# Kernel optimization log

Hardware: AMD Instinct MI355X
Metric: run time of the kernel (lower is better)

The kernel has to match this reference:

```python
"""Two layers of a hybrid autoregressive decoder trunk.

Each layer:
  h  = RMSNorm(x)
  P  = h @ W_in   (one combined projection; columns partitioned among all head groups + branch gates)
  A  = RWKV-7 time mixing (8 heads x 64, data-dependent decay, delta-rule vector state, value residual)
  B  = stick-breaking attention (8 heads x 64, QK-norm, no positional encoding, strictly causal)
  M  = cross-attention into 256 memory tokens (4 heads x 128, QK-norm)
  x += (sum_b sigmoid(G_b) * (branch_b @ W_br[b])) @ W_out
  x += ConvFFN(RMSNorm(x))   (up-proj -> causal depthwise conv width 3 -> SwiGLU -> down-proj)

Inputs:  x (BATCH, SEQ, D_MODEL), mem (BATCH, 256, D_MODEL), stacked per-layer parameters.
Output:  (BATCH, SEQ, D_MODEL).
"""
import jax, jax.numpy as jnp
from jax import lax
import numpy as np

D_MODEL = 1024
BATCH = 8
SEQ = 2048
DEPTH = 2

RWKV_HEADS = 8
RWKV_HD = 64
RWKV_W = RWKV_HEADS * RWKV_HD
DECAY_LORA = 64
ICLR_LORA = 64
VRES_LORA = 32
GATE_LORA = 128
LNX_EPS = 64e-5
SB_HEADS = 8
SB_HD = 64
SB_W = SB_HEADS * SB_HD
SB_BLOCK = 128
MEM_LEN = 256
MEM_HEADS = 4
MEM_HD = 128
MEM_W = MEM_HEADS * MEM_HD
N_BRANCH = 3
BRANCH_W = 512
D_FF = 2816
CONV_W = 3
NORM_EPS = 1e-6

RWKV_SPLITS = (RWKV_W, RWKV_W, RWKV_W, DECAY_LORA, ICLR_LORA, GATE_LORA)
RWKV_COLS = sum(RWKV_SPLITS)
IN_COLS = RWKV_COLS + 3 * SB_W + MEM_W + N_BRANCH * D_MODEL


def rms_norm(x, g, eps=NORM_EPS):
    xf = x.astype(jnp.float32)
    y = xf * lax.rsqrt(jnp.mean(xf * xf, axis=-1, keepdims=True) + eps)
    return (y * g.astype(jnp.float32)).astype(x.dtype)


def split_heads(t, h, d):
    return t.reshape(t.shape[:-1] + (h, d))


def token_shift(p, mu):
    prev = jnp.pad(p, ((0, 0), (1, 0), (0, 0)))[:, :-1]
    return p + (prev - p) * mu


def rwkv7_recurrence(r, decay, k, v, kk, a):
    b, t, h, n = r.shape
    xs = tuple(jnp.moveaxis(z, 1, 0) for z in (r, decay, k, v, kk, a))

    def step(S, inp):
        r_t, w_t, k_t, v_t, kk_t, a_t = inp
        sa = jnp.einsum('bhij,bhj->bhi', S, -kk_t)
        S = (S * w_t[:, :, None, :]
             + sa[..., None] * (kk_t * a_t)[:, :, None, :]
             + v_t[..., None] * k_t[:, :, None, :])
        y_t = jnp.einsum('bhij,bhj->bhi', S, r_t)
        return S, y_t

    S0 = jnp.zeros((b, h, n, n), jnp.float32)
    _, ys = lax.scan(step, S0, xs)
    return jnp.moveaxis(ys, 0, 1)


def rwkv7_branch(p, mu, w0, w2, a0, a2, g2, k_k, k_a, r_k, lnx_g, lnx_b, v_first, vres):
    dt = p.dtype
    p = token_shift(p, mu)
    idx = list(np.cumsum(RWKV_SPLITS)[:-1])
    r, k, v, wl, al, gl = jnp.split(p, idx, axis=-1)
    f32 = jnp.float32
    w = -jax.nn.softplus(-(w0 + jnp.tanh(wl) @ w2).astype(f32)) - 0.5
    decay = jnp.exp(-jnp.exp(w))
    a = jax.nn.sigmoid((a0 + al @ a2).astype(f32))
    g = jax.nn.sigmoid(gl) @ g2
    if vres is None:
        v_first = v
    else:
        v0, v1, v2 = vres
        v = v + (v_first - v) * jax.nn.sigmoid(v0 + (v @ v1) @ v2)
    kk = split_heads((k * k_k).astype(f32), RWKV_HEADS, RWKV_HD)
    kk = kk / jnp.maximum(jnp.sqrt(jnp.sum(kk * kk, axis=-1, keepdims=True)), 1e-12)
    k = k.astype(f32) * (1.0 + (a - 1.0) * k_a.astype(f32))
    rh = split_heads(r.astype(f32), RWKV_HEADS, RWKV_HD)
    kh = split_heads(k, RWKV_HEADS, RWKV_HD)
    vh = split_heads(v.astype(f32), RWKV_HEADS, RWKV_HD)
    ah = split_heads(a, RWKV_HEADS, RWKV_HD)
    dh = split_heads(decay, RWKV_HEADS, RWKV_HD)
    y = rwkv7_recurrence(rh, dh, kh, vh, kk, ah)
    mean = jnp.mean(y, axis=-1, keepdims=True)
    var = jnp.mean(jnp.square(y - mean), axis=-1, keepdims=True)
    y = (y - mean) * lax.rsqrt(var + LNX_EPS)
    y = y.reshape(y.shape[:2] + (RWKV_W,)) * lnx_g.astype(f32) + lnx_b.astype(f32)
    bonus = jnp.sum(rh * kh * r_k.astype(f32), axis=-1, keepdims=True) * vh
    y = (y + bonus.reshape(y.shape)) * g.astype(f32)
    return y.astype(dt), v_first


def stick_breaking_attention(q, k, v):
    t_len = q.shape[2]
    scale = SB_HD ** -0.5
    outs = []
    for blk in range(t_len // SB_BLOCK):
        start = blk * SB_BLOCK
        end = start + SB_BLOCK
        qb = q[:, :, start:end]
        kb = k[:, :, :end]
        vb = v[:, :, :end]
        z = jnp.einsum('bhqd,bhkd->bhqk', qb, kb).astype(jnp.float32) * scale
        t_idx = start + jnp.arange(SB_BLOCK)
        s_idx = jnp.arange(end)
        mask = s_idx[None, :] < t_idx[:, None]
        log_1mb = jnp.where(mask, jax.nn.log_sigmoid(-z), 0.0)
        log_between = lax.cumsum(log_1mb, axis=3, reverse=True) - log_1mb
        attn = jnp.where(mask, jnp.exp(jax.nn.log_sigmoid(z) + log_between), 0.0)
        outs.append(jnp.einsum('bhqk,bhkd->bhqd', attn.astype(v.dtype), vb))
    return jnp.concatenate(outs, axis=2)


def stick_breaking_branch(p, q_g, k_g):
    b, t, _ = p.shape
    q, k, v = jnp.split(p, 3, axis=-1)
    q = rms_norm(split_heads(q, SB_HEADS, SB_HD), q_g).transpose(0, 2, 1, 3)
    k = rms_norm(split_heads(k, SB_HEADS, SB_HD), k_g).transpose(0, 2, 1, 3)
    v = split_heads(v, SB_HEADS, SB_HD).transpose(0, 2, 1, 3)
    o = stick_breaking_attention(q, k, v)
    return o.transpose(0, 2, 1, 3).reshape(b, t, SB_W)


def memory_branch(q, mem, mem_g, w_kv, q_g, k_g):
    b, t, _ = q.shape
    kv = rms_norm(mem, mem_g) @ w_kv
    mk, mv = jnp.split(kv, 2, axis=-1)
    qh = rms_norm(split_heads(q, MEM_HEADS, MEM_HD), q_g)
    kh = rms_norm(split_heads(mk, MEM_HEADS, MEM_HD), k_g)
    vh = split_heads(mv, MEM_HEADS, MEM_HD)
    s = jnp.einsum('bthd,bmhd->bhtm', qh, kh).astype(jnp.float32) * (MEM_HD ** -0.5)
    pr = jax.nn.softmax(s, axis=-1).astype(vh.dtype)
    o = jnp.einsum('bhtm,bmhd->bthd', pr, vh)
    return o.reshape(b, t, MEM_W)


def conv_ffn(x, g, w_up, conv_w, conv_b, w_down):
    h = rms_norm(x, g) @ w_up
    t = h.shape[1]
    hp = jnp.pad(h, ((0, 0), (CONV_W - 1, 0), (0, 0)))
    acc = conv_b + hp[:, 0:t] * conv_w[0]
    for i in range(1, CONV_W):
        acc = acc + hp[:, i:i + t] * conv_w[i]
    gate, val = jnp.split(acc, 2, axis=-1)
    return (jax.nn.silu(gate) * val) @ w_down


def setup_inputs(seed: int = 0) -> dict:
    key = jax.random.key(seed)
    ks = jax.random.split(key, 40)
    f32 = jnp.float32
    nrm = lambda k, s, sc: jax.random.normal(k, s, f32) * sc
    gain = lambda k, s: 1.0 + 0.05 * jax.random.normal(k, s, f32)
    L = DEPTH
    return {
        "x": nrm(ks[0], (BATCH, SEQ, D_MODEL), 1.0),
        "mem": nrm(ks[1], (BATCH, MEM_LEN, D_MODEL), 1.0),
        "norm1_g": gain(ks[2], (L, D_MODEL)),
        "w_in": nrm(ks[3], (L, D_MODEL, IN_COLS), D_MODEL ** -0.5),
        "shift_mu": jax.random.uniform(ks[4], (L, RWKV_COLS), f32, 0.0, 1.0),
        "decay_w0": jax.random.uniform(ks[5], (L, RWKV_W), f32, -6.0, 1.0),
        "decay_w2": nrm(ks[6], (L, DECAY_LORA, RWKV_W), 0.5 * DECAY_LORA ** -0.5),
        "iclr_a0": nrm(ks[7], (L, RWKV_W), 0.1),
        "iclr_a2": nrm(ks[8], (L, ICLR_LORA, RWKV_W), ICLR_LORA ** -0.5),
        "gate_g2": nrm(ks[9], (L, GATE_LORA, RWKV_W), GATE_LORA ** -0.5),
        "k_k": 0.85 + 0.05 * jax.random.normal(ks[10], (L, RWKV_W), f32),
        "k_a": gain(ks[11], (L, RWKV_W)),
        "r_k": nrm(ks[12], (L, RWKV_HEADS, RWKV_HD), 0.1),
        "lnx_g": gain(ks[13], (L, RWKV_W)),
        "lnx_b": nrm(ks[14], (L, RWKV_W), 0.02),
        "vres_v0": 1.0 + 0.1 * jax.random.normal(ks[15], (L - 1, RWKV_W), f32),
        "vres_v1": nrm(ks[16], (L - 1, RWKV_W, VRES_LORA), RWKV_W ** -0.5),
        "vres_v2": nrm(ks[17], (L - 1, VRES_LORA, RWKV_W), VRES_LORA ** -0.5),
        "sb_q_norm_g": gain(ks[18], (L, SB_HD)),
        "sb_k_norm_g": gain(ks[19], (L, SB_HD)),
        "mem_norm_g": gain(ks[20], (L, D_MODEL)),
        "w_mem_kv": nrm(ks[21], (L, D_MODEL, 2 * MEM_W), D_MODEL ** -0.5),
        "mem_q_norm_g": gain(ks[22], (L, MEM_HD)),
        "mem_k_norm_g": gain(ks[23], (L, MEM_HD)),
        "w_branch": nrm(ks[24], (L, N_BRANCH, BRANCH_W, D_MODEL), BRANCH_W ** -0.5),
        "w_out": nrm(ks[25], (L, D_MODEL, D_MODEL), D_MODEL ** -0.5),
        "norm2_g": gain(ks[26], (L, D_MODEL)),
        "w_up": nrm(ks[27], (L, D_MODEL, 2 * D_FF), D_MODEL ** -0.5),
        "conv_w": nrm(ks[28], (L, CONV_W, 2 * D_FF), CONV_W ** -0.5),
        "conv_b": nrm(ks[29], (L, 2 * D_FF), 0.02),
        "w_down": nrm(ks[30], (L, D_FF, D_MODEL), D_FF ** -0.5),
    }


def reference(x, mem, norm1_g, w_in, shift_mu, decay_w0, decay_w2, iclr_a0, iclr_a2, gate_g2,
              k_k, k_a, r_k, lnx_g, lnx_b, vres_v0, vres_v1, vres_v2, sb_q_norm_g, sb_k_norm_g,
              mem_norm_g, w_mem_kv, mem_q_norm_g, mem_k_norm_g, w_branch, w_out, norm2_g,
              w_up, conv_w, conv_b, w_down):
    b, t, _ = x.shape
    cut = [RWKV_COLS, RWKV_COLS + 3 * SB_W, RWKV_COLS + 3 * SB_W + MEM_W]
    v_first = None
    for l in range(DEPTH):
        h = rms_norm(x, norm1_g[l])
        proj = h @ w_in[l]
        p_rwkv, p_sb, q_mem, gate_logits = jnp.split(proj, cut, axis=-1)
        vres = None if l == 0 else (vres_v0[l - 1], vres_v1[l - 1], vres_v2[l - 1])
        y_a, v_first = rwkv7_branch(p_rwkv, shift_mu[l], decay_w0[l], decay_w2[l], iclr_a0[l],
                                    iclr_a2[l], gate_g2[l], k_k[l], k_a[l], r_k[l], lnx_g[l],
                                    lnx_b[l], v_first, vres)
        y_b = stick_breaking_branch(p_sb, sb_q_norm_g[l], sb_k_norm_g[l])
        y_m = memory_branch(q_mem, mem, mem_norm_g[l], w_mem_kv[l], mem_q_norm_g[l], mem_k_norm_g[l])
        ys = jnp.stack([y_a, y_b.astype(y_a.dtype), y_m.astype(y_a.dtype)], axis=2)
        branch_out = jnp.einsum('btnc,ncd->btnd', ys, w_branch[l])
        gates = jax.nn.sigmoid(gate_logits.reshape(b, t, N_BRANCH, D_MODEL))
        merged = jnp.sum(gates * branch_out, axis=2)
        x = x + merged @ w_out[l]
        x = x + conv_ffn(x, norm2_g[l], w_up[l], conv_w[l], conv_b[l], w_down[l])
    return x
```

## Files before the change

kernel.hip:

```cpp
#include <hip/hip_runtime.h>
#include <hip/hip_cooperative_groups.h>
#include <cstdint>
#include <cstdio>

typedef unsigned short bf16;
typedef _Float16 f16;

constexpr int BATCH = 8, SEQ = 2048, D = 1024, M = BATCH * SEQ;
constexpr int RW = 512, NH = 8, HD = 64;
constexpr int RWKV_COLS = 1792, IN_COLS = 6912;
constexpr int MEM_LEN = 256, MEM_ROWS = BATCH * MEM_LEN;
constexpr int DFF = 2816, DFF2 = 5632;
constexpr float NORM_EPS = 1e-6f, LNX_EPS = 64e-5f;

constexpr size_t MiB = 1u << 20;
constexpr size_t WS_CTL = 37 * MiB + MiB / 4;
constexpr size_t WS_WINT = 1 * MiB;
constexpr size_t WS_WUPT = WS_WINT + 13 * MiB + MiB / 2;
constexpr size_t WS_WDNT = WS_WUPT + 11 * MiB;
constexpr size_t WS_WBRT = WS_WDNT + 5 * MiB + MiB / 2;
constexpr size_t WS_WOUTT = WS_WBRT + 3 * MiB;
constexpr size_t WS_WLORA = WS_WOUTT + 2 * MiB;
constexpr size_t WS_V1T = WS_WLORA + 3 * MiB / 4;
constexpr size_t WS_V2T = WS_V1T + MiB / 4;
constexpr size_t WS_VFIRST = 38 * MiB;
constexpr size_t WS_XBA = 54 * MiB;
constexpr size_t WS_KVMEM = 86 * MiB;
constexpr size_t WS_SSQ = 94 * MiB;
constexpr size_t WS_NRM = 95 * MiB;
constexpr size_t WS_SSQM = WS_NRM + MiB / 2;
constexpr size_t WS_R = 96 * MiB;
constexpr size_t SLOT = 16 * MiB;
#define RS(i) (WS_R + (size_t)(i) * SLOT)
static_assert(WS_V2T + MiB / 4 == WS_CTL && WS_CTL + 65536 <= WS_VFIRST, "weights region");
static_assert(RS(10) <= 256 * MiB, "ws");

__device__ __forceinline__ int opaque_tid() { int t = threadIdx.x; asm volatile("" : "+v"(t)); return t; }
__device__ __forceinline__ float bf2f(bf16 v) { return __uint_as_float((unsigned)v << 16); }
__device__ __forceinline__ bf16 f2bf(float f) { unsigned u = __float_as_uint(f); return (bf16)((u + 0x7fffu + ((u >> 16) & 1u)) >> 16); }
__device__ __forceinline__ float sigmoidf_(float x) { return 1.f / (1.f + __expf(-x)); }
__device__ __forceinline__ float softplusf_(float x) { return fmaxf(x, 0.f) + log1pf(__expf(-fabsf(x))); }
__device__ __forceinline__ float shfl_xor_t(float v, int m) { return __builtin_bit_cast(float, __builtin_amdgcn_ds_bpermute((int)(((threadIdx.x & 63u) ^ (unsigned)m) << 2), __builtin_bit_cast(int, v))); }
__device__ __forceinline__ float wave_sum(float v) {
#pragma unroll
    for (int o = 1; o < 64; o <<= 1) v += shfl_xor_t(v, o);
    return v;
}
__device__ __forceinline__ float wave_max(float v) {
#pragma unroll
    for (int o = 1; o < 64; o <<= 1) v = fmaxf(v, shfl_xor_t(v, o));
    return v;
}
__device__ __forceinline__ float rstd_of(const float* ssq, int r) {
    const float4* p = (const float4*)(ssq + 16 * (size_t)r);
    const float4 a = p[0], b = p[1], c = p[2], d = p[3];
    const float s = (((a.x + a.y) + (a.z + a.w)) + ((b.x + b.y) + (b.z + b.w))) + (((c.x + c.y) + (c.z + c.w)) + ((d.x + d.y) + (d.z + d.w)));
    return rsqrtf(s * (1.f / 1024.f) + NORM_EPS);
}

namespace pg8 {
#define PG8_LAS __attribute__((address_space(3)))
typedef unsigned short bf16_t;
typedef short bf16x8 __attribute__((ext_vector_type(8)));
typedef float f32x4 __attribute__((ext_vector_type(4)));
typedef unsigned u32x4 __attribute__((ext_vector_type(4)));
typedef unsigned u32x2 __attribute__((ext_vector_type(2)));
constexpr int BM = 256, BK = 64, HALF = 128, HTB = HALF * BK * 2, STAGE_BYTES = 8 * HTB, NXCD = 8, WGM = 8;

__host__ __device__ __forceinline__ int lds_byte(int r, int c) { const int st = (r >> 4) * 2 + (c >> 5), rr = r & 15, cc = c & 31, ob = rr * 64 + cc * 2; return st * 1024 + (ob ^ (((ob >> 9) & 1) << 5)); }
__host__ __device__ __forceinline__ void stage_rc(int b, int& R, int& C) { const int st = b / 1024, sb = b % 1024, swz = sb ^ (((sb >> 9) & 1) << 5); R = (st >> 1) * 16 + swz / 64; C = (st & 1) * 32 + (swz % 64) / 2; }
__host__ __device__ __forceinline__ int perm32(int rho) { const int n = rho >> 4, i = rho & 15; return 8 * (i >> 2) + 4 * n + (i & 3); }

struct Unit { int pm, pn; };
struct Gemm { const bf16_t* A; const bf16_t* A1; const bf16_t* A2; const bf16_t* Bt; };

template <int NM, int NN> struct StaticOrderT {
    int G, c;
    __device__ __forceinline__ bool next(int i, Unit& u) const {
        constexpr int nwg = NM * NN;
        const int L = i * G + c; if (c < 0 || L >= nwg) return false;
        int wgid = L; { constexpr int q = nwg / NXCD, r = nwg % NXCD; const int xcd = wgid % NXCD, off = wgid / NXCD; wgid = (xcd < r ? xcd * (q + 1) : r * (q + 1) + (xcd - r) * q) + off; }
        constexpr int nig = WGM * NN; const int gid = wgid / nig, fm = gid * WGM, gsz = (NM - fm) < WGM ? (NM - fm) : WGM;
        u.pm = fm + ((wgid % nig) % gsz); u.pn = (wgid % nig) / gsz; return true;
    }
};

typedef float f32x2k __attribute__((ext_vector_type(2))); typedef __bf16 bf16x2k __attribute__((ext_vector_type(2)));
__device__ __forceinline__ unsigned cvt_pk_bf16(float lo, float hi) { f32x2k v = {lo, hi}; bf16x2k b = __builtin_convertvector(v, bf16x2k); return __builtin_bit_cast(unsigned, b); }

template <class Epi, bool ALIGN_EPI, int M_, int N_, int K_, int LDA_, int SEGT_>
__device__ __forceinline__ void gemm_phase(PG8_LAS unsigned char* lds, const Gemm g, int G_, int c_, const Epi& E) {
    const StaticOrderT<M_ / BM, N_ / BM> S{G_, c_};
    const int tid = opaque_tid(), wid = __builtin_amdgcn_readfirstlane(tid >> 6), lane = tid & 63, wr = wid >> 2, wc = wid & 3, fr = lane & 15, fq = lane >> 4;
    constexpr int K = K_, nt = K / BK, lda = LDA_, segt = SEGT_;
    unsigned voffA[2], voffB[2];
#pragma unroll
    for (int i = 0; i < 2; ++i) { int R, C; stage_rc(tid * 16 + i * 8192, R, C); const int Rb = Epi::PERM ? ((R & ~31) + perm32(R & 31)) : R;
        voffA[i] = (unsigned)(R * lda + C) * 2u; voffB[i] = (unsigned)(Rb * K + C) * 2u; }
    constexpr size_t kstep = (size_t)(BK * 2);
    constexpr size_t hstepA = (size_t)HALF * lda * 2, hstepB = (size_t)HALF * K * 2;
    constexpr size_t tstepA = 2 * hstepA, tstepB = 2 * hstepB;
    const unsigned ldsw = (unsigned)wid * 1024u;
    const int aoff = lds_byte(wr * 64 + fr, fq * 8), boff = lds_byte(wc * 32 + fr, fq * 8);
    auto atile = [&](int pm, int t) -> const char* { if constexpr (segt >= nt) { return (const char*)g.A + (size_t)pm * tstepA + (size_t)t * kstep; }
        else { const int s = t / segt; const bf16_t* b = (s == 0) ? g.A : ((s == 1) ? g.A1 : g.A2); return (const char*)b + (size_t)pm * tstepA + (size_t)(t - s * segt) * kstep; } };
#define PG8_SA(b, h) (((b) * 2 + (h)) * HTB)
#define PG8_SB(b, h) ((4 + (b) * 2 + (h)) * HTB)
#define PG8_STAGE(bufoff, gbase, voff) do { _Pragma("unroll") for (int _i = 0; _i < 2; ++_i) \
        __builtin_amdgcn_global_load_lds((const unsigned*)((const char*)(gbase) + (voff)[_i]), (PG8_LAS unsigned*)(lds + (bufoff) + ldsw + _i * 8192), 16, 0, 0); } while (0)
#define PG8_LDA(dst, b, h) do { _Pragma("unroll") for (int m = 0; m < 4; ++m) _Pragma("unroll") for (int k = 0; k < 2; ++k) dst[m][k] = *(const PG8_LAS bf16x8*)(lds + PG8_SA(b, h) + aoff + m * 2048 + k * 1024); } while (0)
#define PG8_LDB(dst, b, h) do { _Pragma("unroll") for (int n = 0; n < 2; ++n) _Pragma("unroll") for (int k = 0; k < 2; ++k) dst[n][k] = *(const PG8_LAS bf16x8*)(lds + PG8_SB(b, h) + boff + n * 2048 + k * 1024); } while (0)
#define PG8_MMA(ai, bj, At, Bt) do { __builtin_amdgcn_s_setprio(1); _Pragma("unroll") for (int m = 0; m < 4; ++m) _Pragma("unroll") for (int n = 0; n < 2; ++n) _Pragma("unroll") for (int k = 0; k < 2; ++k) \
        acc[ai][bj][m][n] = __builtin_amdgcn_mfma_f32_16x16x32_bf16(Bt[n][k], At[m][k], acc[ai][bj][m][n], 0, 0, 0); __builtin_amdgcn_s_setprio(0); } while (0)
#define PG8_WAIT_V(n) asm volatile("s_waitcnt vmcnt(" #n ")" ::: "memory")
#define PG8_WAIT_L(n) asm volatile("s_waitcnt lgkmcnt(" #n ")" ::: "memory")
#define PG8_BAR __builtin_amdgcn_s_barrier()
#define PG8_SCHED __builtin_amdgcn_sched_barrier(0)
    Unit cur, nxt; int ui = 0;
    if (!S.next(0, cur)) return;
    f32x4 acc[2][2][4][2];
#pragma unroll
    for (int a = 0; a < 2; ++a)
#pragma unroll
        for (int b = 0; b < 2; ++b)
#pragma unroll
            for (int m = 0; m < 4; ++m)
#pragma unroll
                for (int n = 0; n < 2; ++n) acc[a][b][m][n] = (f32x4){0.f, 0.f, 0.f, 0.f};
    bf16x8 At[4][2], B0[2][2], B1[2][2];
    const char* cB = (const char*)g.Bt + (size_t)cur.pn * tstepB;
    {
        const char* cA0 = atile(cur.pm, 0); const char* cA1 = atile(cur.pm, 1);
        PG8_STAGE(PG8_SB(0, 0), cB, voffB); PG8_STAGE(PG8_SB(0, 1), cB + hstepB, voffB); PG8_STAGE(PG8_SA(0, 0), cA0, voffA); PG8_STAGE(PG8_SA(0, 1), cA0 + hstepA, voffA);
        if (wr == 1) PG8_BAR;
        PG8_WAIT_V(2); PG8_BAR;
        PG8_STAGE(PG8_SB(1, 0), cB + kstep, voffB); PG8_STAGE(PG8_SA(1, 0), cA1, voffA); PG8_STAGE(PG8_SB(1, 1), cB + hstepB + kstep, voffB);
        PG8_WAIT_V(6); PG8_BAR;
    }
    for (;;) {
        const bool has_next = S.next(ui + 1, nxt);
        const int npm = has_next ? nxt.pm : cur.pm;
        const char* nB = has_next ? (const char*)g.Bt + (size_t)nxt.pn * tstepB : cB;
#pragma unroll 1
        for (int t = 0; t < nt; t += 2) {
            const bool last = (t == nt - 2);
            if constexpr (Epi::HAS_HOOK) E.khook(acc, cur, t, wr, wc, fr, fq);
            const char* a1 = atile(cur.pm, t + 1);
            const char* a2 = last ? atile(npm, 0) : atile(cur.pm, t + 2); const char* b2 = last ? nB : cB + (size_t)(t + 2) * kstep;
            const char* a3 = last ? atile(npm, 1) : atile(cur.pm, t + 3); const char* b3 = b2 + kstep;
            PG8_LDB(B0, 0, 0); PG8_LDB(B1, 0, 1); PG8_SCHED; PG8_LDA(At, 0, 0); PG8_STAGE(PG8_SA(1, 1), a1 + hstepA, voffA);
            PG8_WAIT_V(8); PG8_WAIT_L(0); PG8_BAR; PG8_MMA(0, 0, At, B0); PG8_MMA(0, 1, At, B1); PG8_BAR; PG8_SCHED;
            PG8_LDA(At, 0, 1); PG8_STAGE(PG8_SB(0, 0), b2, voffB); PG8_STAGE(PG8_SB(0, 1), b2 + hstepB, voffB); PG8_STAGE(PG8_SA(0, 0), a2, voffA);
            PG8_WAIT_V(8); PG8_WAIT_L(0); PG8_BAR; PG8_MMA(1, 0, At, B0); PG8_MMA(1, 1, At, B1); PG8_BAR; PG8_SCHED;
            PG8_LDB(B0, 1, 0); PG8_LDB(B1, 1, 1); PG8_SCHED; PG8_LDA(At, 1, 0); PG8_STAGE(PG8_SA(0, 1), a2 + hstepA, voffA);
            PG8_WAIT_V(8); PG8_WAIT_L(0); PG8_BAR; PG8_MMA(0, 0, At, B0); PG8_MMA(0, 1, At, B1); PG8_BAR; PG8_SCHED;
            PG8_LDA(At, 1, 1); PG8_STAGE(PG8_SB(1, 0), b3, voffB); PG8_STAGE(PG8_SB(1, 1), b3 + hstepB, voffB); PG8_STAGE(PG8_SA(1, 0), a3, voffA);
            PG8_WAIT_V(8); PG8_WAIT_L(0); PG8_BAR; PG8_MMA(1, 0, At, B0); PG8_MMA(1, 1, At, B1); PG8_BAR; PG8_SCHED;
        }
        if constexpr (ALIGN_EPI) { if (wr == 0) PG8_BAR; }
        E(acc, cur, wr, wc, fr, fq);
        if (!has_next) break;
#pragma unroll
        for (int a = 0; a < 2; ++a)
#pragma unroll
            for (int b = 0; b < 2; ++b)
#pragma unroll
                for (int m = 0; m < 4; ++m)
#pragma unroll
                    for (int n = 0; n < 2; ++n) acc[a][b][m][n] = (f32x4){0.f, 0.f, 0.f, 0.f};
        cur = nxt; cB = nB; ++ui;
        if constexpr (ALIGN_EPI) { if (wr == 1) PG8_BAR; }
    }
    PG8_WAIT_V(0);
    if constexpr (!ALIGN_EPI) { if (wr == 0) PG8_BAR; }
    PG8_BAR;
#undef PG8_SA
#undef PG8_SB
#undef PG8_STAGE
#undef PG8_LDA
#undef PG8_LDB
#undef PG8_MMA
#undef PG8_WAIT_V
#undef PG8_WAIT_L
#undef PG8_BAR
#undef PG8_SCHED
}

__device__ __forceinline__ void rstd8(const float* ssq, int row0, int fq, float (&rs)[2][4]) {
    f32x4 p[2][4];
#pragma unroll
    for (int ai = 0; ai < 2; ++ai)
#pragma unroll
        for (int m = 0; m < 4; ++m) p[ai][m] = *(const f32x4*)(ssq + 16 * (size_t)(row0 + ai * HALF + m * 16) + 4 * fq);
#pragma unroll
    for (int ai = 0; ai < 2; ++ai)
#pragma unroll
        for (int m = 0; m < 4; ++m) { float t = (p[ai][m][0] + p[ai][m][1]) + (p[ai][m][2] + p[ai][m][3]); t += shfl_xor_t(t, 16); t += shfl_xor_t(t, 32); rs[ai][m] = rsqrtf(t * (1.f / 1024.f) + 1e-6f); }
    asm volatile("" ::: "memory");
}
__device__ __forceinline__ void rstd4(const float* ssq, int row0, int fq, float (&rs)[4]) {
    f32x4 p[4];
#pragma unroll
    for (int m = 0; m < 4; ++m) p[m] = *(const f32x4*)(ssq + 16 * (size_t)(row0 + m * 16) + 4 * fq);
#pragma unroll
    for (int m = 0; m < 4; ++m) { float t = (p[m][0] + p[m][1]) + (p[m][2] + p[m][3]); t += shfl_xor_t(t, 16); t += shfl_xor_t(t, 32); rs[m] = rsqrtf(t * (1.f / 1024.f) + 1e-6f); }
    asm volatile("" ::: "memory");
}
__device__ __forceinline__ float rstd16(const float* ssq, int r) {
    const f32x4* p = (const f32x4*)(ssq + 16 * (size_t)r);
    const f32x4 a = p[0], b = p[1], c = p[2], d = p[3];
    const float s = (((a[0] + a[1]) + (a[2] + a[3])) + ((b[0] + b[1]) + (b[2] + b[3]))) + (((c[0] + c[1]) + (c[2] + c[3])) + ((d[0] + d[1]) + (d[2] + d[3])));
    return rsqrtf(s * (1.f / 1024.f) + 1e-6f);
}
__device__ __forceinline__ float bfl(unsigned w) { return __uint_as_float(w << 16); }
__device__ __forceinline__ float bfh(unsigned w) { return __uint_as_float(w & 0xffff0000u); }
__device__ __forceinline__ float sigm(float x) { return __builtin_amdgcn_rcpf(1.f + __expf(-x)); }

struct EpiRowScale {
    static constexpr bool PERM = true, HAS_HOOK = false;
    bf16_t* O; const float* ssq; int ldc; int act;
    __device__ __forceinline__ void operator()(const f32x4 (&acc)[2][2][4][2], const Unit& u, int wr, int wc, int fr, int fq) const {
        const int row0 = u.pm * BM + wr * 64 + fr, col0 = u.pn * BM + wc * 32 + 8 * fq;
        float rs8[2][4];
        if (ssq) rstd8(ssq, row0, fq, rs8);
#pragma unroll
        for (int ai = 0; ai < 2; ++ai)
#pragma unroll
            for (int m = 0; m < 4; ++m) { const int r = row0 + ai * HALF + m * 16; const float rs = ssq ? rs8[ai][m] : 1.f; bf16_t* rowp = O + (size_t)r * ldc + col0;
#pragma unroll
                for (int bj = 0; bj < 2; ++bj) { f32x4 v0 = acc[ai][bj][m][0] * rs, v1 = acc[ai][bj][m][1] * rs;
                    if (act == 1) {
#pragma unroll
                        for (int i = 0; i < 4; ++i) { v0[i] = sigm(v0[i]); v1[i] = sigm(v1[i]); } }
                    u32x4 w; w.x = cvt_pk_bf16(v0[0], v0[1]); w.y = cvt_pk_bf16(v0[2], v0[3]); w.z = cvt_pk_bf16(v1[0], v1[1]); w.w = cvt_pk_bf16(v1[2], v1[3]);
                    *(u32x4*)(rowp + bj * HALF) = w; } }
    }
};
__device__ __forceinline__ unsigned pk_f16(float lo, float hi) { const _Float16 a = (_Float16)lo, b = (_Float16)hi; return (unsigned)__builtin_bit_cast(unsigned short, a) | ((unsigned)__builtin_bit_cast(unsigned short, b) << 16); }
struct EpiLora {
    static constexpr bool PERM = true, HAS_HOOK = false;
    unsigned short* base; const float* w0; const float* a0;
    __device__ __forceinline__ void operator()(const f32x4 (&acc)[2][2][4][2], const Unit& u, int wr, int wc, int fr, int fq) const {
        const int kind = u.pn >> 1;
        const int row0 = u.pm * BM + wr * 64 + fr, col0 = (u.pn & 1) * BM + wc * 32 + 8 * fq;
        unsigned short* O = base + (size_t)kind * ((size_t)16384 * 512);
        f32x4 bv[2][2];
#pragma unroll
        for (int bj = 0; bj < 2; ++bj)
#pragma unroll
            for (int n = 0; n < 2; ++n) { const f32x4 b0 = *(const f32x4*)(w0 + col0 + bj * HALF + 4 * n), b1 = *(const f32x4*)(a0 + col0 + bj * HALF + 4 * n);
                bv[bj][n] = (kind == 0) ? b0 : ((kind == 1) ? b1 : (f32x4){0.f, 0.f, 0.f, 0.f}); }
#pragma unroll
        for (int ai = 0; ai < 2; ++ai)
#pragma unroll
            for (int m = 0; m < 4; ++m) { unsigned short* rowp = O + (size_t)(row0 + ai * HALF + m * 16) * 512 + col0;
#pragma unroll
                for (int bj = 0; bj < 2; ++bj) { float o[8];
#pragma unroll
                    for (int i = 0; i < 8; ++i) o[i] = acc[ai][bj][m][i >> 2][i & 3] + bv[bj][i >> 2][i & 3];
                    u32x4 w;
                    if (kind == 0) {
#pragma unroll
                        for (int i = 0; i < 8; ++i) o[i] = -0.60653066f * __builtin_amdgcn_rcpf(1.f + __expf(-o[i]));
                        w.x = pk_f16(o[0], o[1]); w.y = pk_f16(o[2], o[3]); w.z = pk_f16(o[4], o[5]); w.w = pk_f16(o[6], o[7]);
                    } else {
                        if (kind == 1) {
#pragma unroll
                            for (int i = 0; i < 8; ++i) o[i] = sigm(o[i]); }
                        w.x = cvt_pk_bf16(o[0], o[1]); w.y = cvt_pk_bf16(o[2], o[3]); w.z = cvt_pk_bf16(o[4], o[5]); w.w = cvt_pk_bf16(o[6], o[7]);
                    }
                    *(u32x4*)(rowp + bj * HALF) = w; } }
    }
};
struct EpiVres {
    static constexpr bool PERM = true, HAS_HOOK = false;
    const bf16_t* v; const bf16_t* vf; const float* v0; bf16_t* O;
    __device__ __forceinline__ void operator()(const f32x4 (&acc)[2][2][4][2], const Unit& u, int wr, int wc, int fr, int fq) const {
        const int row0 = u.pm * BM + wr * 64 + fr, col0 = u.pn * BM + wc * 32 + 8 * fq;
#pragma unroll
        for (int ai = 0; ai < 2; ++ai)
#pragma unroll
            for (int m = 0; m < 4; ++m) { const size_t off = (size_t)(row0 + ai * HALF + m * 16) * 512 + col0;
#pragma unroll
                for (int bj = 0; bj < 2; ++bj) {
                    const u32x4 vv = *(const u32x4*)(v + off + bj * HALF), ff = *(const u32x4*)(vf + off + bj * HALF);
                    const f32x4 b0 = *(const f32x4*)(v0 + col0 + bj * HALF), b1 = *(const f32x4*)(v0 + col0 + bj * HALF + 4);
                    float o[8];
#pragma unroll
                    for (int i = 0; i < 8; ++i) { const unsigned vw = vv[i >> 1], fw = ff[i >> 1]; const float x = (i & 1) ? bfh(vw) : bfl(vw), f = (i & 1) ? bfh(fw) : bfl(fw);
                        const float z = ((i < 4) ? b0[i & 3] : b1[i & 3]) + acc[ai][bj][m][i >> 2][i & 3]; o[i] = x + (f - x) * sigm(z); }
                    u32x4 w; w.x = cvt_pk_bf16(o[0], o[1]); w.y = cvt_pk_bf16(o[2], o[3]); w.z = cvt_pk_bf16(o[4], o[5]); w.w = cvt_pk_bf16(o[6], o[7]);
                    *(u32x4*)(O + off + bj * HALF) = w; } }
    }
};
template <bool XIN_BF16, bool WRITE_F32> struct EpiResidual {
    static constexpr bool PERM = true, HAS_HOOK = false;
    const float* xin; const bf16_t* xinb; float* xout; bf16_t* xb; float* ssq;
    __device__ __forceinline__ void operator()(const f32x4 (&acc)[2][2][4][2], const Unit& u, int wr, int wc, int fr, int fq) const {
        const int row0 = u.pm * BM + wr * 64 + fr, col0 = u.pn * BM + wc * 32 + 8 * fq;
#pragma unroll
        for (int ai = 0; ai < 2; ++ai) {
            u32x4 xi[4][2]; f32x4 xf[4][2][2];
#pragma unroll
            for (int m = 0; m < 4; ++m)
#pragma unroll
                for (int bj = 0; bj < 2; ++bj) { const size_t o = (size_t)(row0 + ai * HALF + m * 16) * 1024 + col0 + bj * HALF;
                    if constexpr (XIN_BF16) xi[m][bj] = *(const u32x4*)(xinb + o);
                    else { xf[m][bj][0] = *(const f32x4*)(xin + o); xf[m][bj][1] = *(const f32x4*)(xin + o + 4); } }
            asm volatile("" ::: "memory");
#pragma unroll
            for (int m = 0; m < 4; ++m) { const int r = row0 + ai * HALF + m * 16; float s = 0.f;
#pragma unroll
                for (int bj = 0; bj < 2; ++bj) { const size_t o = (size_t)r * 1024 + col0 + bj * HALF;
                    f32x4 x0, x1;
                    if constexpr (XIN_BF16) { const u32x4 wv = xi[m][bj]; x0 = (f32x4){bfl(wv.x), bfh(wv.x), bfl(wv.y), bfh(wv.y)} + acc[ai][bj][m][0]; x1 = (f32x4){bfl(wv.z), bfh(wv.z), bfl(wv.w), bfh(wv.w)} + acc[ai][bj][m][1]; }
                    else { x0 = xf[m][bj][0] + acc[ai][bj][m][0]; x1 = xf[m][bj][1] + acc[ai][bj][m][1]; }
                    if constexpr (WRITE_F32) { *(f32x4*)(xout + o) = x0; *(f32x4*)(xout + o + 4) = x1; }
                    else {
                        s += ((x0[0] * x0[0] + x0[1] * x0[1]) + (x0[2] * x0[2] + x0[3] * x0[3])) + ((x1[0] * x1[0] + x1[1] * x1[1]) + (x1[2] * x1[2] + x1[3] * x1[3]));
                        u32x4 w; w.x = cvt_pk_bf16(x0[0], x0[1]); w.y = cvt_pk_bf16(x0[2], x0[3]); w.z = cvt_pk_bf16(x1[0], x1[1]); w.w = cvt_pk_bf16(x1[2], x1[3]); *(u32x4*)(xb + o) = w; } }
                if constexpr (!WRITE_F32) { s += shfl_xor_t(s, 16); s += shfl_xor_t(s, 32);
                    if (fq == 0) ssq[(size_t)r * 16 + u.pn * 4 + wc] = s; } }
        }
    }
};
__device__ __forceinline__ size_t gate_chunk(int pm, int pnG, int wave, int i, int lane) { return ((((size_t)pm * 12 + pnG) * 8 + wave) * 16 + i) * 512 + (size_t)lane * 8; }
struct EpiGatesFrag {
    static constexpr bool PERM = true, HAS_HOOK = false;
    bf16_t* O; const float* ssq;
    __device__ __forceinline__ void operator()(const f32x4 (&acc)[2][2][4][2], const Unit& u, int wr, int wc, int fr, int fq) const {
        const int row0 = u.pm * BM + wr * 64 + fr, wave = wr * 4 + wc, lane = fq * 16 + fr;
        float rs8[2][4];
        rstd8(ssq, row0, fq, rs8);
#pragma unroll
        for (int ai = 0; ai < 2; ++ai)
#pragma unroll
            for (int m = 0; m < 4; ++m) { const float rs = rs8[ai][m];
#pragma unroll
                for (int bj = 0; bj < 2; ++bj) { f32x4 v0 = acc[ai][bj][m][0] * rs, v1 = acc[ai][bj][m][1] * rs;
#pragma unroll
                    for (int i = 0; i < 4; ++i) { v0[i] = __expf(-fmaxf(v0[i], -60.f)); v1[i] = __expf(-fmaxf(v1[i], -60.f)); }
                    u32x4 w; w.x = cvt_pk_bf16(v0[0], v0[1]); w.y = cvt_pk_bf16(v0[2], v0[3]); w.z = cvt_pk_bf16(v1[0], v1[1]); w.w = cvt_pk_bf16(v1[2], v1[3]);
                    *(u32x4*)(O + gate_chunk(u.pm, u.pn, wave, (ai * 4 + m) * 2 + bj, lane)) = w; } }
    }
};
struct EpiGated {
    static constexpr bool PERM = true, HAS_HOOK = true;
    const bf16_t* gates; bf16_t* O;
    __device__ __forceinline__ void khook(f32x4 (&acc)[2][2][4][2], const Unit& u, int t, int wr, int wc, int fr, int fq) const {
        if (t != 8 && t != 16) return;
        const int b = (t >> 3) - 1, wave = wr * 4 + wc, lane = fq * 16 + fr;
#pragma unroll
        for (int ai = 0; ai < 2; ++ai)
#pragma unroll
            for (int mp = 0; mp < 2; ++mp) {
                u32x4 w0[2][2], w1[2][2];
#pragma unroll
                for (int mm = 0; mm < 2; ++mm)
#pragma unroll
                    for (int bj = 0; bj < 2; ++bj) { const int i = (ai * 4 + 2 * mp + mm) * 2 + bj;
                        w0[mm][bj] = *(const u32x4*)(gates + gate_chunk(u.pm, b * 4 + u.pn, wave, i, lane)); w1[mm][bj] = *(const u32x4*)(gates + gate_chunk(u.pm, (b + 1) * 4 + u.pn, wave, i, lane)); }
                asm volatile("" ::: "memory");
#pragma unroll
                for (int mm = 0; mm < 2; ++mm)
#pragma unroll
                    for (int bj = 0; bj < 2; ++bj) { const int m = 2 * mp + mm;
#pragma unroll
                        for (int n = 0; n < 2; ++n) { const unsigned a0 = n ? w0[mm][bj].z : w0[mm][bj].x, a1 = n ? w0[mm][bj].w : w0[mm][bj].y, c0 = n ? w1[mm][bj].z : w1[mm][bj].x, c1 = n ? w1[mm][bj].w : w1[mm][bj].y;
                            f32x4 r;
                            r[0] = (1.f + bfl(c0)) * __builtin_amdgcn_rcpf(1.f + bfl(a0)); r[1] = (1.f + bfh(c0)) * __builtin_amdgcn_rcpf(1.f + bfh(a0));
                            r[2] = (1.f + bfl(c1)) * __builtin_amdgcn_rcpf(1.f + bfl(a1)); r[3] = (1.f + bfh(c1)) * __builtin_amdgcn_rcpf(1.f + bfh(a1));
                            acc[ai][bj][m][n] *= r; } }
                asm volatile("" ::: "memory");
            }
    }
    __device__ __forceinline__ void operator()(const f32x4 (&acc)[2][2][4][2], const Unit& u, int wr, int wc, int fr, int fq) const {
        const int row0 = u.pm * BM + wr * 64 + fr, col0 = u.pn * BM + wc * 32 + 8 * fq, wave = wr * 4 + wc, lane = fq * 16 + fr;
#pragma unroll
        for (int ai = 0; ai < 2; ++ai) {
            u32x4 w2[4][2];
#pragma unroll
            for (int m = 0; m < 4; ++m)
#pragma unroll
                for (int bj = 0; bj < 2; ++bj) w2[m][bj] = *(const u32x4*)(gates + gate_chunk(u.pm, 8 + u.pn, wave, (ai * 4 + m) * 2 + bj, lane));
            asm volatile("" ::: "memory");
#pragma unroll
            for (int m = 0; m < 4; ++m) { const int r = row0 + ai * HALF + m * 16;
#pragma unroll
                for (int bj = 0; bj < 2; ++bj) { const u32x4 g2 = w2[m][bj];
                    const f32x4 a0 = acc[ai][bj][m][0], a1 = acc[ai][bj][m][1];
                    u32x4 w; w.x = cvt_pk_bf16(a0[0] * __builtin_amdgcn_rcpf(1.f + bfl(g2.x)), a0[1] * __builtin_amdgcn_rcpf(1.f + bfh(g2.x))); w.y = cvt_pk_bf16(a0[2] * __builtin_amdgcn_rcpf(1.f + bfl(g2.y)), a0[3] * __builtin_amdgcn_rcpf(1.f + bfh(g2.y)));
                    w.z = cvt_pk_bf16(a1[0] * __builtin_amdgcn_rcpf(1.f + bfl(g2.z)), a1[1] * __builtin_amdgcn_rcpf(1.f + bfh(g2.z))); w.w = cvt_pk_bf16(a1[2] * __builtin_amdgcn_rcpf(1.f + bfl(g2.w)), a1[3] * __builtin_amdgcn_rcpf(1.f + bfh(g2.w)));
                    *(u32x4*)(O + (size_t)r * 1024 + col0 + bj * HALF) = w; } }
        }
    }
};
template <int N> __device__ __forceinline__ float ror16(float v) { return __builtin_bit_cast(float, __builtin_amdgcn_update_dpp(0, __builtin_bit_cast(int, v), 0x120 + N, 0xf, 0xf, false)); }
__device__ __forceinline__ float silu_mul(float g, float v) { return g * __builtin_amdgcn_rcpf(1.f + __expf(-g)) * v; }
struct EpiConv {
    static constexpr bool PERM = true, HAS_HOOK = false;
    const float* ssq; const float* cw; const float* cb; bf16_t* U; float* side;
    __device__ __forceinline__ void operator()(const f32x4 (&acc)[2][2][4][2], const Unit& u, int wr, int wc, int fr, int fq) const {
        const int ch0 = u.pn * 128 + wc * 32 + 8 * fq;
        float rsa[4], rsb[4];
        rstd4(ssq, u.pm * BM + wr * 64 + fr, fq, rsa); rstd4(ssq, u.pm * BM + HALF + wr * 64 + fr, fq, rsb);
#pragma unroll
        for (int n = 0; n < 2; ++n) {
            const int ch = ch0 + 4 * n;
            const f32x4 g0 = *(const f32x4*)(cw + ch), g1 = *(const f32x4*)(cw + 5632 + ch), g2 = *(const f32x4*)(cw + 2 * 5632 + ch), gb = *(const f32x4*)(cb + ch);
            const f32x4 v0 = *(const f32x4*)(cw + 2816 + ch), v1 = *(const f32x4*)(cw + 5632 + 2816 + ch), v2 = *(const f32x4*)(cw + 2 * 5632 + 2816 + ch), vb = *(const f32x4*)(cb + 2816 + ch);
#pragma unroll
            for (int ai = 0; ai < 2; ++ai) {
                const int cid = u.pm * 4 + ai * 2 + wr;
                f32x4 pg = (f32x4){0.f, 0.f, 0.f, 0.f}, pv = pg;
#pragma unroll
                for (int m = 0; m < 4; ++m) {
                    const float rsm = ai ? rsb[m] : rsa[m];
                    const f32x4 cg = acc[ai][0][m][n] * rsm, cv = acc[ai][1][m][n] * rsm;
                    if ((m == 0 && fr < 2) || (m == 3 && fr >= 14)) { const int rr = (m == 0) ? fr : fr - 12;
                        float* sp = side + (((size_t)cid * 4 + rr) * 2) * 2816 + ch; *(f32x4*)sp = cg; *(f32x4*)(sp + 2816) = cv; }
                    f32x4 G, V;
#pragma unroll
                    for (int i = 0; i < 4; ++i) {
                        const float y1g = (fr == 15) ? pg[i] : cg[i], y2g = (fr >= 14) ? pg[i] : cg[i];
                        const float y1v = (fr == 15) ? pv[i] : cv[i], y2v = (fr >= 14) ? pv[i] : cv[i];
                        const float h1g = ror16<1>(y1g), h2g = ror16<2>(y2g), h1v = ror16<1>(y1v), h2v = ror16<2>(y2v);
                        G[i] = gb[i] + g0[i] * h2g + g1[i] * h1g + g2[i] * cg[i];
                        V[i] = vb[i] + v0[i] * h2v + v1[i] * h1v + v2[i] * cv[i];
                    }
                    u32x2 w; w.x = cvt_pk_bf16(silu_mul(G[0], V[0]), silu_mul(G[1], V[1])); w.y = cvt_pk_bf16(silu_mul(G[2], V[2]), silu_mul(G[3], V[3]));
                    *(u32x2*)(U + (size_t)(u.pm * BM + ai * HALF + wr * 64 + m * 16 + fr) * 2816 + ch) = w;
                    pg = cg; pv = cv;
                }
            }
        }
    }
};
}


#define LAS3 __attribute__((address_space(3)))
typedef float f32x4v __attribute__((ext_vector_type(4)));
typedef float f32x2v __attribute__((ext_vector_type(2)));
typedef unsigned u32x2v __attribute__((ext_vector_type(2)));
typedef unsigned u32x4v __attribute__((ext_vector_type(4)));
template <int CTRL> __device__ __forceinline__ float dppf(float v) { return __builtin_bit_cast(float, __builtin_amdgcn_update_dpp(0, __builtin_bit_cast(int, v), CTRL, 0xf, 0xf, true)); }
__device__ __forceinline__ float allsum16(float v) { v += dppf<0xB1>(v); v += dppf<0x4E>(v); v += dppf<0x141>(v); v += dppf<0x140>(v); return v; }
struct ScanArgs { const bf16* r_s; const bf16* k_s; const bf16* v; const bf16* a; const unsigned short* ld; const float* nrm; const float* k_k; const float* k_a; bf16* y_raw; const float* r_k; float* bonus; };
__device__ __forceinline__ float bf_lo(unsigned w) { return __uint_as_float(w << 16); }
__device__ __forceinline__ float bf_hi(unsigned w) { return __uint_as_float(w & 0xffff0000u); }
__device__ __forceinline__ float h_lo(unsigned w) { return (float)__builtin_bit_cast(_Float16, (unsigned short)(w & 0xffffu)); }
__device__ __forceinline__ float h_hi(unsigned w) { return (float)__builtin_bit_cast(_Float16, (unsigned short)(w >> 16)); }

typedef short bf16x8s __attribute__((ext_vector_type(8)));
typedef float f32x4c __attribute__((ext_vector_type(4)));
constexpr int CS_ROW = 144;
constexpr int CS_TR = 40;
constexpr int RC_P = 0, RC_RT = RC_P + 16 * CS_ROW, RC_KB = RC_RT + 16 * CS_ROW, RC_SM = RC_KB + 64 * 80, RC_GC = RC_SM + 16 * CS_ROW, RC_BYTES = RC_GC + 256;
static_assert(RC_BYTES == 12288, "record size");
__device__ __forceinline__ int rc_pos(int key) { return (key & 32) + 8 * ((key >> 2) & 3) + 4 * ((key >> 4) & 1) + (key & 3); }
constexpr int PS_KT = 0, PS_RT = PS_KT + 16 * CS_ROW, PS_KH = PS_RT + 16 * CS_ROW, PS_BH = PS_KH + 16 * CS_ROW, PS_KTT = PS_BH + 16 * CS_ROW, PS_AB = PS_KTT + 64 * CS_TR, PS_TM = PS_AB + 1024, PS_R2 = PS_TM + 16 * CS_TR, PS_BYTES = PS_R2 + 16 * CS_ROW;
static_assert(PS_BYTES % 16 == 0 && 8 * PS_BYTES <= 147456 - 64, "producer scratch");
constexpr int SL_VT = RC_BYTES, SL_BYTES = SL_VT + 64 * CS_TR, CS_GRP = 2, CS_RING = 4 * CS_GRP;
static_assert(SL_BYTES % 16 == 0 && CS_RING * SL_BYTES <= 147456 - 64, "consumer ring");
constexpr int CS_NCHUNK = SEQ / 16, CS_NITEM = 64 * CS_NCHUNK;
constexpr int CS_NA = (int)((64u << 20) / RC_BYTES);
struct CsRec { unsigned char* a; unsigned char* b; unsigned char* c; };
__device__ __forceinline__ unsigned char* cs_rec(const CsRec& R, int item) {
    constexpr int NB = (int)((32u << 20) / RC_BYTES);
    return item < CS_NA ? R.a + (size_t)item * RC_BYTES : (item < CS_NA + NB ? R.b + (size_t)(item - CS_NA) * RC_BYTES : R.c + (size_t)(item - CS_NA - NB) * RC_BYTES);
}
static_assert(CS_NA + (int)((32u << 20) / RC_BYTES) + (int)((16u << 20) / RC_BYTES) >= CS_NITEM, "record space");

typedef short bf16x4s __attribute__((ext_vector_type(4)));
__device__ __forceinline__ bf16x4s frag4(const LAS3 unsigned char* p) { return __builtin_bit_cast(bf16x4s, *(const LAS3 u32x2v*)p); }
__device__ __forceinline__ bf16x8s frag_2x4(const LAS3 unsigned char* p0, const LAS3 unsigned char* p1) {
    const u32x2v a = *(const LAS3 u32x2v*)p0, b = *(const LAS3 u32x2v*)p1; const u32x4v f = {a[0], a[1], b[0], b[1]}; return __builtin_bit_cast(bf16x8s, f); }
__device__ __forceinline__ bf16x4s pack4(const f32x4c& x) { const u32x2v f = {pg8::cvt_pk_bf16(x[0], x[1]), pg8::cvt_pk_bf16(x[2], x[3])}; return __builtin_bit_cast(bf16x4s, f); }
__device__ __forceinline__ f32x4c zero4_opaque() { int zi = 0; asm volatile("" : "+s"(zi)); const float zf = __builtin_bit_cast(float, zi); f32x4c z = {zf, zf, zf, zf}; asm volatile("" : "+v"(z)); return z; }
__device__ __forceinline__ bf16x8s pad8(bf16x4s a) { const u32x2v w = __builtin_bit_cast(u32x2v, a); const u32x4v f = {w[0], w[1], 0u, 0u}; return __builtin_bit_cast(bf16x8s, f); }
#define MFMA16K(a, b, c) __builtin_amdgcn_mfma_f32_16x16x32_bf16(pad8(a), pad8(b), c, 0, 0, 0)
#define MFMA16(a, b, c) __builtin_amdgcn_mfma_f32_16x16x32_bf16(a, b, c, 0, 0, 0)

__device__ __forceinline__ void cscan_produce(LAS3 unsigned char* sc, const ScanArgs& A, const CsRec& R, int gw_, int NGW_) {
    const int lane = opaque_tid() & 63, li = lane & 15, lq = lane >> 4;
    unsigned wrk[16]; unsigned short wa_[16], wl_[16]; float rnv;
    auto load_raw = [&](int item_v) {
        const int item = __builtin_amdgcn_readfirstlane(item_v);
        const int bh = item >> 7, c = item & 127, b = bh >> 3, h = bh & 7;
        const size_t row0 = (size_t)b * SEQ + (size_t)c * 16;
        const unsigned* prk = (const unsigned*)A.r_s + row0 * 512 + h * 64 + lane; const bf16* pa = A.a + row0 * 512 + h * 64 + lane;
        const unsigned short* pl = A.ld + row0 * 512 + h * 64 + lane; const float* pn = A.nrm + row0 * 8 + h;
#pragma unroll
        for (int s = 0; s < 16; ++s) { wrk[s] = prk[s * 512]; wa_[s] = pa[s * 512]; wl_[s] = pl[s * 512]; }
        rnv = pn[(lane & 15) * 8];
    };
    if (gw_ < CS_NITEM) load_raw(gw_);
    for (int item_v = gw_; item_v < CS_NITEM; item_v += NGW_) {
        const int item = __builtin_amdgcn_readfirstlane(item_v);
        const int h = (item >> 7) & 7;
        const float kkc = A.k_k[h * 64 + lane], kac = A.k_a[h * 64 + lane], rkc = A.r_k[h * 64 + lane];
        unsigned char* rec = cs_rec(R, item);
        float g = 1.f, kh4[4], bh4[4];
        const int lp2 = 2 * rc_pos(lane);
        unsigned ktw[8];
#pragma unroll
        for (int s = 0; s < 16; ++s) {
            const float r = __uint_as_float(wrk[s] << 16), k = __uint_as_float(wrk[s] & 0xffff0000u), aa = __uint_as_float((unsigned)wa_[s] << 16);
            const float dec = __expf((float)__builtin_bit_cast(_Float16, wl_[s]));
            const float gm1 = g; g *= dec;
            const float ig = __builtin_amdgcn_rcpf(g);
            const float rns = __builtin_bit_cast(float, __builtin_amdgcn_readlane(__builtin_bit_cast(int, rnv), s));
            const float kk = k * kkc * rns, bb = kk * aa, kt = k * (1.f + (aa - 1.f) * kac);
            const float ktil = kk * gm1, khs = kt * ig, bhs = bb * ig; kh4[s & 3] = khs; bh4[s & 3] = -bhs;
            const unsigned w0 = pg8::cvt_pk_bf16(ktil, khs), w1 = pg8::cvt_pk_bf16(bhs, r * g);
            *(LAS3 unsigned short*)(sc + PS_R2 + s * CS_ROW + lp2) = (unsigned short)(pg8::cvt_pk_bf16(r * g * rkc, 0.f) & 0xffffu);
            *(LAS3 unsigned short*)(sc + PS_KT + s * CS_ROW + lp2) = (unsigned short)(w0 & 0xffffu);
            *(LAS3 unsigned short*)(sc + PS_KH + s * CS_ROW + lp2) = (unsigned short)(w0 >> 16);
            *(LAS3 unsigned short*)(sc + PS_BH + s * CS_ROW + lp2) = (unsigned short)(w1 & 0xffffu);
            *(LAS3 unsigned short*)(sc + PS_RT + s * CS_ROW + lp2) = (unsigned short)(w1 >> 16);
            if (s & 1) ktw[s >> 1] |= (w0 & 0xffffu) << 16; else ktw[s >> 1] = w0 & 0xffffu;
            if ((s & 3) == 3) { const int q4 = s >> 2;
                *(u32x4v*)(rec + RC_KB + lane * 80 + 16 * q4) = (u32x4v){pg8::cvt_pk_bf16(kh4[0], kh4[1]), pg8::cvt_pk_bf16(kh4[2], kh4[3]), pg8::cvt_pk_bf16(bh4[0], bh4[1]), pg8::cvt_pk_bf16(bh4[2], bh4[3])}; }
        }
        *(float*)(rec + RC_GC + 4 * lane) = g;
#pragma unroll
        for (int q4 = 0; q4 < 4; ++q4) *(LAS3 u32x2v*)(sc + PS_KTT + lane * CS_TR + 8 * q4) = (u32x2v){ktw[2 * q4], ktw[2 * q4 + 1]};
        if (item + NGW_ < CS_NITEM) load_raw(item + NGW_);
        asm volatile("s_waitcnt lgkmcnt(0)" ::: "memory");
        f32x4c ak = zero4_opaque(), ab = zero4_opaque(), bk = zero4_opaque(), bb4 = zero4_opaque(), bd = zero4_opaque();
#pragma unroll
        for (int st = 0; st < 2; ++st) {
            const bf16x8s fkt = *(const LAS3 bf16x8s*)(sc + PS_KT + li * CS_ROW + 64 * st + 16 * lq), frt = *(const LAS3 bf16x8s*)(sc + PS_RT + li * CS_ROW + 64 * st + 16 * lq);
            const bf16x8s fkh = *(const LAS3 bf16x8s*)(sc + PS_KH + li * CS_ROW + 64 * st + 16 * lq), fbh = *(const LAS3 bf16x8s*)(sc + PS_BH + li * CS_ROW + 64 * st + 16 * lq);
            ak = MFMA16(fkt, fkh, ak); ab = MFMA16(fkt, fbh, ab); bk = MFMA16(frt, fkh, bk); bb4 = MFMA16(frt, fbh, bb4);
            bd = MFMA16(*(const LAS3 bf16x8s*)(sc + PS_R2 + li * CS_ROW + 64 * st + 16 * lq), fkh, bd);
        }
        if ((li >> 2) == lq) { const int c_ = li & 3; const float bv = c_ == 0 ? bd[0] : (c_ == 1 ? bd[1] : (c_ == 2 ? bd[2] : bd[3]));
            A.bonus[((size_t)(item >> 10) * SEQ + (size_t)(item & 127) * 16 + li) * 8 + h] = bv; }
        {
            float akm[4], bkm[4], bbm[4];
#pragma unroll
            for (int c = 0; c < 4; ++c) { const int so = 4 * lq + c; const bool strict = li < so, incl = li <= so;
                akm[c] = strict ? ak[c] : 0.f; bkm[c] = incl ? bk[c] : 0.f; bbm[c] = incl ? -bb4[c] : 0.f;
                *(LAS3 float*)(sc + PS_AB + (so * 16 + li) * 4) = strict ? ab[c] : 0.f; }
#pragma unroll
            for (int c = 0; c < 4; c += 2) { const unsigned wa = pg8::cvt_pk_bf16(akm[c], akm[c + 1]), wb = pg8::cvt_pk_bf16(bkm[c], bkm[c + 1]), wn = pg8::cvt_pk_bf16(bbm[c], bbm[c + 1]);
                LAS3 unsigned char* r0 = sc + PS_KH + (4 * lq + c) * CS_ROW + 32 * (li >> 2) + 2 * (li & 3); LAS3 unsigned char* r1 = r0 + CS_ROW;
                *(LAS3 unsigned short*)(r0) = (unsigned short)(wa & 0xffffu); *(LAS3 unsigned short*)(r1) = (unsigned short)(wa >> 16);
                *(LAS3 unsigned short*)(r0 + 16) = (unsigned short)(wb & 0xffffu); *(LAS3 unsigned short*)(r1 + 16) = (unsigned short)(wb >> 16);
                *(LAS3 unsigned short*)(r0 + 24) = (unsigned short)(wn & 0xffffu); *(LAS3 unsigned short*)(r1 + 24) = (unsigned short)(wn >> 16); }
        }
        asm volatile("s_waitcnt lgkmcnt(0)" ::: "memory");
        {
            float x[16];
            int lio = li; asm volatile("" : "+v"(lio));
#pragma unroll
            for (int s = 0; s < 16; ++s) {
                float acc0 = (s == lio) ? 1.f : 0.f, acc1 = 0.f;
#pragma unroll
                for (int q4 = 0; q4 < (s + 3) / 4; ++q4) { const f32x4c nrow = *(const LAS3 f32x4c*)(sc + PS_AB + (s * 16 + 4 * q4) * 4);
#pragma unroll
                    for (int e = 0; e < 4; ++e) if (4 * q4 + e < s) { if (e & 1) acc1 = fmaf(-nrow[e], x[4 * q4 + e], acc1); else acc0 = fmaf(-nrow[e], x[4 * q4 + e], acc0); } }
                x[s] = acc0 + acc1;
            }
            if (lq == 0) {
#pragma unroll
                for (int s = 0; s < 16; s += 2) { const unsigned wt = pg8::cvt_pk_bf16(x[s], x[s + 1]);
                    *(LAS3 unsigned short*)(sc + PS_TM + s * CS_TR + 2 * li) = (unsigned short)(wt & 0xffffu); *(LAS3 unsigned short*)(sc + PS_TM + (s + 1) * CS_TR + 2 * li) = (unsigned short)(wt >> 16);
                    *(LAS3 unsigned short*)(sc + PS_KH + s * CS_ROW + 32 * (li >> 2) + 8 + 2 * (li & 3)) = (unsigned short)(wt & 0xffffu); *(LAS3 unsigned short*)(sc + PS_KH + (s + 1) * CS_ROW + 32 * (li >> 2) + 8 + 2 * (li & 3)) = (unsigned short)(wt >> 16); }
            }
        }
        asm volatile("s_waitcnt lgkmcnt(0)" ::: "memory");
        const bf16x4s ftm = frag4(sc + PS_TM + li * CS_TR + 8 * lq);
#pragma unroll
        for (int tk = 0; tk < 4; ++tk) {
            const f32x4c pt = MFMA16K(ftm, frag4(sc + PS_KTT + (16 * tk + li) * CS_TR + 8 * lq), zero4_opaque());
#pragma unroll
            for (int c = 0; c < 4; c += 2) { const unsigned wp = pg8::cvt_pk_bf16(pt[c], pt[c + 1]);
                *(LAS3 unsigned short*)(sc + PS_KT + (4 * lq + c) * CS_ROW + 2 * rc_pos(16 * tk + li)) = (unsigned short)(wp & 0xffffu); *(LAS3 unsigned short*)(sc + PS_KT + (4 * lq + c + 1) * CS_ROW + 2 * rc_pos(16 * tk + li)) = (unsigned short)(wp >> 16); }
        }
        static_assert(PS_KT == 0 && PS_RT == 2304 && PS_KH == 4608 && RC_P == 0 && RC_RT == 2304, "staging order");
#pragma unroll
        for (int i = 0; i < 7; ++i) { const int pi = lane + 64 * i;
            if (i < 6 || pi < 432) { const u32x4v d = *(const LAS3 u32x4v*)(sc + 16 * pi); *(u32x4v*)(rec + (pi < 288 ? 16 * pi : RC_SM + 16 * (pi - 288))) = d; } }
        asm volatile("s_waitcnt lgkmcnt(0)" ::: "memory");
    }
}

struct CsOps { u32x2v fv; u32x4v sm0, sm1, p0, p1, r0, r1, kb[4]; f32x4c gc[4]; };
__device__ __forceinline__ void cs_load_ops(CsOps& o, const LAS3 unsigned char* sl, int w, int li, int lq) {
    o.fv = *(const LAS3 u32x2v*)(sl + SL_VT + (16 * w + li) * CS_TR + 8 * lq);
    o.sm0 = *(const LAS3 u32x4v*)(sl + RC_SM + li * CS_ROW + 32 * lq); o.sm1 = *(const LAS3 u32x4v*)(sl + RC_SM + li * CS_ROW + 32 * lq + 16);
    o.p0 = *(const LAS3 u32x4v*)(sl + RC_P + li * CS_ROW + 16 * lq); o.p1 = *(const LAS3 u32x4v*)(sl + RC_P + li * CS_ROW + 64 + 16 * lq);
    o.r0 = *(const LAS3 u32x4v*)(sl + RC_RT + li * CS_ROW + 16 * lq); o.r1 = *(const LAS3 u32x4v*)(sl + RC_RT + li * CS_ROW + 64 + 16 * lq);
#pragma unroll
    for (int tk = 0; tk < 4; ++tk) { o.kb[tk] = *(const LAS3 u32x4v*)(sl + RC_KB + (16 * tk + li) * 80 + 16 * lq); o.gc[tk] = *(const LAS3 f32x4c*)(sl + RC_GC + (16 * tk + 4 * lq) * 4); }
}
#define CS_B8(x) __builtin_bit_cast(bf16x8s, x)
__device__ __forceinline__ void cs_chunk(const CsOps& o, f32x4c (&H)[4], const f32x4c& Z, bf16* yp) {
    const u32x4v fvp = {o.fv[0], o.fv[1], 0u, 0u};
    const f32x4c akv = MFMA16(CS_B8(((u32x4v){o.sm0[0], o.sm0[1], 0u, 0u})), CS_B8(fvp), Z);
    u32x4v hb0 = {pg8::cvt_pk_bf16(H[0][0], H[0][1]), pg8::cvt_pk_bf16(H[0][2], H[0][3]), pg8::cvt_pk_bf16(H[1][0], H[1][1]), pg8::cvt_pk_bf16(H[1][2], H[1][3])};
    u32x4v hb1 = {pg8::cvt_pk_bf16(H[2][0], H[2][1]), pg8::cvt_pk_bf16(H[2][2], H[2][3]), pg8::cvt_pk_bf16(H[3][0], H[3][1]), pg8::cvt_pk_bf16(H[3][2], H[3][3])};
    f32x4c Y = MFMA16(CS_B8(o.r0), CS_B8(hb0), Z);
    Y = MFMA16(CS_B8(o.r1), CS_B8(hb1), Y);
    f32x4c U = MFMA16(CS_B8(((u32x4v){o.sm0[2], o.sm0[3], 0u, 0u})), CS_B8(((u32x4v){pg8::cvt_pk_bf16(akv[0], akv[1]), pg8::cvt_pk_bf16(akv[2], akv[3]), 0u, 0u})), Z);
    U = MFMA16(CS_B8(o.p0), CS_B8(hb0), U);
    U = MFMA16(CS_B8(o.p1), CS_B8(hb1), U);
    const u32x4v vu = {o.fv[0], o.fv[1], pg8::cvt_pk_bf16(U[0], U[1]), pg8::cvt_pk_bf16(U[2], U[3])};
    Y = MFMA16(CS_B8(o.sm1), CS_B8(vu), Y);
#pragma unroll
    for (int e = 0; e < 4; e += 2) { const unsigned wy = pg8::cvt_pk_bf16(Y[e], Y[e + 1]); yp[(size_t)e * 512] = (bf16)(wy & 0xffffu); yp[(size_t)(e + 1) * 512] = (bf16)(wy >> 16); }
#pragma unroll
    for (int tk = 0; tk < 4; ++tk) H[tk] = MFMA16(CS_B8(o.kb[tk]), CS_B8(vu), H[tk]) * o.gc[tk];
}
__device__ __forceinline__ void cscan_consume(LAS3 unsigned char* lds, const ScanArgs& A, const CsRec& R, int bh) {
    const int tid = opaque_tid(), lane = tid & 63, wave = __builtin_amdgcn_readfirstlane(tid >> 6), li = lane & 15, lq = lane >> 4;
    const int b = bh >> 3, h = bh & 7;
    const size_t rowbase = (size_t)b * SEQ;
    constexpr int NROUND = CS_NCHUNK / CS_GRP;
    if (wave >= 4) {
        const int lt = tid - 256;
        u32x4v rg[4][CS_GRP][3]; u32x2v vg[4][CS_GRP];
#define CS_LD(g_, S_) do { _Pragma("unroll") for (int k = 0; k < CS_GRP; ++k) { const int c_ = CS_GRP * (g_) + k; const unsigned char* rec_ = cs_rec(R, bh * CS_NCHUNK + c_); \
            _Pragma("unroll") for (int i = 0; i < 3; ++i) rg[S_][k][i] = *(const u32x4v*)(rec_ + (lt + 256 * i) * 16); \
            vg[S_][k] = *(const u32x2v*)(A.v + (rowbase + (size_t)c_ * 16 + (lt >> 4)) * 512 + h * 64 + 4 * (lt & 15)); } } while (0)
#define CS_ST(S_) do { _Pragma("unroll") for (int k = 0; k < CS_GRP; ++k) { LAS3 unsigned char* sl_ = lds + ((S_) * CS_GRP + k) * SL_BYTES; \
            _Pragma("unroll") for (int i = 0; i < 3; ++i) *(LAS3 u32x4v*)(sl_ + (lt + 256 * i) * 16) = rg[S_][k][i]; \
            const int s_ = lt >> 4, ch_ = 4 * (lt & 15); \
            *(LAS3 unsigned short*)(sl_ + SL_VT + (ch_ + 0) * CS_TR + 2 * s_) = (unsigned short)(vg[S_][k][0] & 0xffffu); *(LAS3 unsigned short*)(sl_ + SL_VT + (ch_ + 1) * CS_TR + 2 * s_) = (unsigned short)(vg[S_][k][0] >> 16); \
            *(LAS3 unsigned short*)(sl_ + SL_VT + (ch_ + 2) * CS_TR + 2 * s_) = (unsigned short)(vg[S_][k][1] & 0xffffu); *(LAS3 unsigned short*)(sl_ + SL_VT + (ch_ + 3) * CS_TR + 2 * s_) = (unsigned short)(vg[S_][k][1] >> 16); } } while (0)
        CS_LD(0, 0); CS_LD(1, 1); CS_LD(2, 2); CS_LD(3, 3); CS_ST(0); CS_ST(1); CS_LD(4, 0); CS_LD(5, 1);
        __syncthreads();
        for (int g0 = 0; g0 < NROUND; g0 += 4) {
#pragma unroll
            for (int par = 0; par < 4; ++par) {
                const int g = g0 + par;
                if (g + 2 < NROUND) CS_ST((par + 2) & 3);
                if (g + 6 < NROUND) CS_LD(g + 6, (par + 2) & 3);
                __syncthreads();
            }
        }
#undef CS_LD
#undef CS_ST
    } else {
        const int w = wave;
        f32x4c H[4];
#pragma unroll
        for (int tk = 0; tk < 4; ++tk) H[tk] = zero4_opaque();
        const f32x4c Z = zero4_opaque();
        bf16* yp = A.y_raw + (rowbase + 4 * lq) * 512 + h * 64 + 16 * w + li;
        CsOps oa, ob;
        __syncthreads();
        cs_load_ops(oa, lds, w, li, lq);
#pragma unroll 1
        for (int g = 0; g < NROUND; ++g) {
            const LAS3 unsigned char* sl1 = lds + ((g & 3) * CS_GRP + 1) * SL_BYTES;
            const LAS3 unsigned char* sln = lds + (((g + 1) & 3) * CS_GRP) * SL_BYTES;
            __builtin_amdgcn_s_waitcnt(0xC07F);
            cs_load_ops(ob, sl1, w, li, lq);
            cs_chunk(oa, H, Z, yp);
            __builtin_amdgcn_s_waitcnt(0xC07F);
            cs_load_ops(oa, sln, w, li, lq);
            cs_chunk(ob, H, Z, yp + (size_t)16 * 512);
            yp += (size_t)32 * 512;
            __syncthreads();
        }
    }
}
#undef CS_B8

typedef float f32x16v __attribute__((ext_vector_type(16)));
typedef short bf16x8v __attribute__((ext_vector_type(8)));
typedef short bf16x4v __attribute__((ext_vector_type(4)));
constexpr int SB_KSTR = 144, SB_VSTR = 136;
constexpr int SB_KOFF = 0, SB_VOFF = 64 * SB_KSTR, SB_LDS = SB_VOFF + 64 * SB_VSTR;
typedef float f32x2c __attribute__((ext_vector_type(2))); typedef __bf16 bf16x2c __attribute__((ext_vector_type(2)));
__device__ __forceinline__ unsigned cvtpk_c(float lo, float hi) { f32x2c v = {lo, hi}; bf16x2c b = __builtin_convertvector(v, bf16x2c); return __builtin_bit_cast(unsigned, b); }
struct SbArgs { const bf16* proj_sm; const float* qg; const float* kg; bf16* y_b; };

__device__ __forceinline__ void sb_unit(LAS3 unsigned char* lds, const SbArgs& A, int bh, int u) {
    const int tid = opaque_tid(), lane = tid & 63, wave = __builtin_amdgcn_readfirstlane(tid >> 6), r32 = lane & 31, hh = lane >> 5;
    const int b = bh >> 3, h = bh & 7;
    const size_t rowbase = (size_t)b * SEQ;
    const int qrow = 256 * u + 32 * wave + r32;
    bf16x8v qf[4];
    {
        const bf16* qp = A.proj_sm + (rowbase + qrow) * 2048 + h * 64 + 8 * hh;
        u32x4v raw[4]; float x[4][8]; float ss = 0.f;
#pragma unroll
        for (int d0 = 0; d0 < 4; ++d0) { raw[d0] = *(const u32x4v*)(qp + 16 * d0);
#pragma unroll
            for (int j = 0; j < 8; ++j) { const unsigned w = raw[d0][j >> 1]; x[d0][j] = (j & 1) ? __uint_as_float(w & 0xffff0000u) : __uint_as_float(w << 16); ss += x[d0][j] * x[d0][j]; } }
        { auto rr = __builtin_amdgcn_permlane32_swap(__float_as_uint(ss), __float_as_uint(ss), false, false); ss = __uint_as_float(rr[0]) + __uint_as_float(rr[1]); }
        const float sc = rsqrtf(ss * (1.f / 64.f) + NORM_EPS) * (0.125f * 1.4426950408889634f);
#pragma unroll
        for (int d0 = 0; d0 < 4; ++d0) { const f32x4v g0 = *(const f32x4v*)(A.qg + 16 * d0 + 8 * hh), g1 = *(const f32x4v*)(A.qg + 16 * d0 + 8 * hh + 4);
            u32x4v w; w[0] = cvtpk_c(x[d0][0] * sc * g0[0], x[d0][1] * sc * g0[1]); w[1] = cvtpk_c(x[d0][2] * sc * g0[2], x[d0][3] * sc * g0[3]);
            w[2] = cvtpk_c(x[d0][4] * sc * g1[0], x[d0][5] * sc * g1[1]); w[3] = cvtpk_c(x[d0][6] * sc * g1[2], x[d0][7] * sc * g1[3]);
            qf[d0] = __builtin_bit_cast(bf16x8v, w); }
    }
    const int skv = tid >> 3, sc8 = tid & 7;
    const f32x4v kg0 = *(const f32x4v*)(A.kg + 8 * sc8), kg1 = *(const f32x4v*)(A.kg + 8 * sc8 + 4);
    u32x4v gK, gV;
    auto stage_load = [&](int kt) { const bf16* kp = A.proj_sm + (rowbase + kt * 64 + skv) * 2048 + 512 + h * 64 + 8 * sc8; gK = *(const u32x4v*)kp; gV = *(const u32x4v*)(kp + 512); };
    auto stage_store = [&]() {
        float x[8]; float ss = 0.f;
#pragma unroll
        for (int j = 0; j < 8; ++j) { const unsigned w = gK[j >> 1]; x[j] = (j & 1) ? __uint_as_float(w & 0xffff0000u) : __uint_as_float(w << 16); ss += x[j] * x[j]; }
        ss += shfl_xor_t(ss, 1); ss += shfl_xor_t(ss, 2); ss += shfl_xor_t(ss, 4);
        const float sc = rsqrtf(ss * (1.f / 64.f) + NORM_EPS);
        u32x4v w; w[0] = cvtpk_c(x[0] * sc * kg0[0], x[1] * sc * kg0[1]); w[1] = cvtpk_c(x[2] * sc * kg0[2], x[3] * sc * kg0[3]);
        w[2] = cvtpk_c(x[4] * sc * kg1[0], x[5] * sc * kg1[1]); w[3] = cvtpk_c(x[6] * sc * kg1[2], x[7] * sc * kg1[3]);
        *(LAS3 u32x4v*)(lds + SB_KOFF + skv * SB_KSTR + 16 * sc8) = w;
#pragma unroll
        for (int j = 0; j < 8; ++j) { const unsigned wv = gV[j >> 1]; const unsigned short e = (j & 1) ? (unsigned short)(wv >> 16) : (unsigned short)(wv & 0xffffu);
            *(LAS3 unsigned short*)(lds + SB_VOFF + (8 * sc8 + j) * SB_VSTR + 2 * skv) = e; }
    };
    f32x16v o0, o1;
#pragma unroll
    for (int i = 0; i < 16; ++i) { o0[i] = 0.f; o1[i] = 0.f; }
    float R = 1.f;
    const int kt0 = 4 * u + 3;
    const int qmin = 256 * u + 32 * wave;
    stage_load(kt0);
    for (int kt = kt0; kt >= 0; --kt) {
        const bool mine = __all(R == 0.f);
        {
            LAS3 unsigned* flagw = (LAS3 unsigned*)(lds + SB_LDS);
            if (tid == 0) flagw[0] = 0u;
            __syncthreads();
            if (!mine && lane == 0) flagw[0] = 1u;
            __syncthreads();
            if (flagw[0] == 0u) break;
        }
        stage_store();
        if (kt > 0) stage_load(kt - 1);
        __syncthreads();
        if (kt * 64 <= qmin + 31 && !mine) {
        f32x16v p0, p1;
        {
            const int kb0 = kt * 64 + 4 * hh;
#pragma unroll
            for (int r = 0; r < 16; ++r) { const int kv = kb0 + (r & 3) + 8 * (r >> 2); p0[r] = (kv >= qrow) ? -1e30f : 0.f; p1[r] = (kv + 32 >= qrow) ? -1e30f : 0.f; }
        }
        asm volatile("" : "+v"(p0), "+v"(p1));
        const LAS3 unsigned char* kb = lds + SB_KOFF + r32 * SB_KSTR + 16 * hh;
        const LAS3 unsigned char* vb = lds + SB_VOFF + r32 * SB_VSTR + 8 * hh;
        {
            bf16x8v kf0[4], kf1[4];
#pragma unroll
            for (int d0 = 0; d0 < 4; ++d0) { kf0[d0] = *(const LAS3 bf16x8v*)(kb + 32 * d0); kf1[d0] = *(const LAS3 bf16x8v*)(kb + 32 * SB_KSTR + 32 * d0); }
            asm volatile("" ::: "memory");
#pragma unroll
            for (int d0 = 0; d0 < 4; ++d0) {
                p0 = __builtin_amdgcn_mfma_f32_32x32x16_bf16(kf0[d0], qf[d0], p0, 0, 0, 0);
                p1 = __builtin_amdgcn_mfma_f32_32x32x16_bf16(kf1[d0], qf[d0], p1, 0, 0, 0);
            }
        }
        bf16x4v va[4][2], vc[4][2];
#pragma unroll
        for (int hs = 0; hs < 4; ++hs) { const int kvo = 2 * (32 * (hs >> 1) + 16 * (hs & 1));
            va[hs][0] = *(const LAS3 bf16x4v*)(vb + kvo); va[hs][1] = *(const LAS3 bf16x4v*)(vb + kvo + 16);
            vc[hs][0] = *(const LAS3 bf16x4v*)(vb + 32 * SB_VSTR + kvo); vc[hs][1] = *(const LAS3 bf16x4v*)(vb + 32 * SB_VSTR + kvo + 16); }
        asm volatile("" ::: "memory");
        float bs[8];
#pragma unroll
        for (int g = 0; g < 8; ++g) {
            float run = 1.f;
#pragma unroll
            for (int i = 3; i >= 0; --i) { const float z = (g < 4) ? p0[4 * g + i] : p1[4 * (g - 4) + i];
                const float rn = run * __builtin_amdgcn_rcpf(1.f + __builtin_amdgcn_exp2f(z));
                if (g < 4) p0[4 * g + i] = run - rn; else p1[4 * (g - 4) + i] = run - rn;
                run = rn; }
            bs[g] = run;
        }
        float T = 1.f, off[8];
#pragma unroll
        for (int g = 7; g >= 0; --g) {
            auto rr = __builtin_amdgcn_permlane32_swap(__float_as_uint(bs[g]), __float_as_uint(bs[g]), false, false);
            const float bE = __uint_as_float(rr[0]), bO = __uint_as_float(rr[1]);
            off[g] = R * T * (hh ? 1.f : bO);
            T *= bE * bO;
        }
#pragma unroll
        for (int g = 0; g < 8; ++g)
#pragma unroll
            for (int i = 0; i < 4; ++i) { if (g < 4) p0[4 * g + i] *= off[g]; else p1[4 * (g - 4) + i] *= off[g]; }
        R *= T;
#pragma unroll
        for (int half = 0; half < 2; ++half)
#pragma unroll
            for (int s2 = 0; s2 < 2; ++s2) {
                u32x4v pw;
#pragma unroll
                for (int j = 0; j < 4; ++j) { const float x0 = half ? p1[8 * s2 + 2 * j] : p0[8 * s2 + 2 * j], x1 = half ? p1[8 * s2 + 2 * j + 1] : p0[8 * s2 + 2 * j + 1]; pw[j] = cvtpk_c(x0, x1); }
                const bf16x8v pa = __builtin_bit_cast(bf16x8v, pw);
                const bf16x4v a0 = va[2 * half + s2][0], a1 = va[2 * half + s2][1], c0 = vc[2 * half + s2][0], c1 = vc[2 * half + s2][1];
                const bf16x8v vf0 = (bf16x8v){a0[0], a0[1], a0[2], a0[3], a1[0], a1[1], a1[2], a1[3]};
                const bf16x8v vf1 = (bf16x8v){c0[0], c0[1], c0[2], c0[3], c1[0], c1[1], c1[2], c1[3]};
                o0 = __builtin_amdgcn_mfma_f32_32x32x16_bf16(pa, vf0, o0, 0, 0, 0);
                o1 = __builtin_amdgcn_mfma_f32_32x32x16_bf16(pa, vf1, o1, 0, 0, 0);
            }
        }
    }
    bf16* op = A.y_b + (rowbase + 256 * u + 32 * wave) * 512 + h * 64 + r32;
#pragma unroll
    for (int r = 0; r < 16; ++r) { const int qq = (r & 3) + 8 * (r >> 2) + 4 * hh; op[(size_t)qq * 512] = f2bf(o0[r]); op[(size_t)qq * 512 + 32] = f2bf(o1[r]); }
}

__device__ __forceinline__ void wt_item(const float* __restrict__ src, int ldsrc, const float* __restrict__ scale, bf16* __restrict__ dst, int lddst, int koff, int N, int mode, LAS3 float* scr, int item, int lane) {
    const int nblk = N / 32, kb = item / nblk, nb = item % nblk, k0 = 64 * kb, n0 = 32 * nb;
    int sc0 = n0;
    if (mode == 1) { const int pn = n0 >> 8, j0 = n0 & 255; sc0 = (j0 < 128) ? (128 * pn + j0) : (DFF + 128 * pn + (j0 - 128)); }
    {
        const float* sp = src + (size_t)(k0 + (lane >> 5)) * ldsrc + sc0 + (lane & 31);
#pragma unroll
        for (int i0 = 0; i0 < 32; i0 += 8) { float v[8], sv[8];
#pragma unroll
            for (int i = 0; i < 8; ++i) { v[i] = sp[(size_t)(2 * (i0 + i)) * ldsrc]; sv[i] = scale ? scale[k0 + 2 * (i0 + i) + (lane >> 5)] : 1.f; }
            asm volatile("" ::: "memory");
#pragma unroll
            for (int i = 0; i < 8; ++i) scr[(2 * (i0 + i) + (lane >> 5)) * 33 + (lane & 31)] = v[i] * sv[i]; }
    }
    asm volatile("s_waitcnt lgkmcnt(0)" ::: "memory");
    const int c = lane & 7;
#pragma unroll
    for (int j = 0; j < 4; ++j) { const int n = (lane >> 3) + 8 * j; const LAS3 float* s = scr + (8 * c) * 33 + n;
        pg8::u32x4 o; o.x = pg8::cvt_pk_bf16(s[0 * 33], s[1 * 33]); o.y = pg8::cvt_pk_bf16(s[2 * 33], s[3 * 33]); o.z = pg8::cvt_pk_bf16(s[4 * 33], s[5 * 33]); o.w = pg8::cvt_pk_bf16(s[6 * 33], s[7 * 33]);
        *(pg8::u32x4*)(dst + (size_t)(n0 + n) * lddst + koff + k0 + 8 * c) = o; }
    asm volatile("s_waitcnt lgkmcnt(0)" ::: "memory");
}
__device__ __forceinline__ void wt_job(const float* src, const float* scale, bf16* dst, int ldsrc, int lddst, int koff, int K, int N, int mode, LAS3 float* scr, int gw, int NGW, int lane, int rot) {
    const int ni = (K / 64) * (N / 32);
    int first = gw - (rot % NGW); if (first < 0) first += NGW;
    for (int it = first; it < ni; it += NGW) wt_item(src, ldsrc, scale, dst, lddst, koff, N, mode, scr, it, lane);
}
__device__ __forceinline__ void x_to_xb_rows(const float* __restrict__ x, bf16* __restrict__ xb, float* __restrict__ ssq, int rows, int gw, int NGW, int lane) {
    for (int row0 = gw; row0 < rows; row0 += 2 * NGW) {
        float4 v[2][4];
#pragma unroll
        for (int b = 0; b < 2; ++b) { const int row = (row0 + b * NGW < rows) ? row0 + b * NGW : row0;
#pragma unroll
            for (int q = 0; q < 4; ++q) v[b][q] = *(const float4*)(x + (size_t)row * D + q * 256 + lane * 4); }
        asm volatile("" ::: "memory");
#pragma unroll
        for (int b = 0; b < 2; ++b) { const int row = row0 + b * NGW;
            if (row < rows) {
#pragma unroll
                for (int q = 0; q < 4; ++q) { const float4 w = v[b][q];
                    float s = (w.x * w.x + w.y * w.y) + (w.z * w.z + w.w * w.w);
                    s += shfl_xor_t(s, 1); s += shfl_xor_t(s, 2); s += shfl_xor_t(s, 4); s += shfl_xor_t(s, 8);
                    if ((lane & 15) == 0) ssq[(size_t)row * 16 + q * 4 + (lane >> 4)] = s;
                    pg8::u32x2 o; o.x = pg8::cvt_pk_bf16(w.x, w.y); o.y = pg8::cvt_pk_bf16(w.z, w.w);
                    *(pg8::u32x2*)(xb + (size_t)row * D + q * 256 + lane * 4) = o; } } }
    }
}
__device__ __forceinline__ void memk_norm_rows(bf16* __restrict__ kv, const float* __restrict__ kg, int gw, int NGW, int lane) {
    for (int it = gw; it < MEM_ROWS * 4; it += NGW) {
        bf16* p = kv + (size_t)(it >> 2) * 1024 + (it & 3) * 128 + lane * 2;
        const unsigned w = *(const unsigned*)p; const float a = __uint_as_float(w << 16), b = __uint_as_float(w & 0xffff0000u);
        const float ss = wave_sum(a * a + b * b), rs = rsqrtf(ss * (1.f / 128.f) + NORM_EPS);
        *(unsigned*)p = pg8::cvt_pk_bf16(a * rs * kg[lane * 2], b * rs * kg[lane * 2 + 1]);
    }
}
struct ShiftArgs { const bf16* proj_r; const float* mu; const float* k_k; bf16* r_s; bf16* k_s; bf16* v_s; bf16* lora_in; float* nrm; };
__device__ __forceinline__ float tanh_fast(float x) { const float e = __expf(-2.f * fabsf(x)); const float t = (1.f - e) * __builtin_amdgcn_rcpf(1.f + e); return x < 0.f ? -t : t; }
__device__ __forceinline__ void shift_rows(const ShiftArgs& A, int gw_, int NGW_) {
    const int lane = opaque_tid() & 63;
    f32x4v mu[7];
#pragma unroll
    for (int i = 0; i < 7; ++i) mu[i] = *(const f32x4v*)(A.mu + 4 * (lane + 64 * i));
    const f32x4v kk0 = *(const f32x4v*)(A.k_k + 4 * lane), kk1 = *(const f32x4v*)(A.k_k + 256 + 4 * lane);
    for (int row = gw_; row < M; row += NGW_) {
        const bool has_prev = (row % SEQ) != 0;
        const bf16* cur = A.proj_r + (size_t)row * RWKV_COLS + 4 * lane;
        u32x2v c[7], pv[7];
#pragma unroll
        for (int i = 0; i < 7; ++i) { c[i] = *(const u32x2v*)(cur + 256 * i); pv[i] = has_prev ? *(const u32x2v*)(cur + 256 * i - RWKV_COLS) : (u32x2v){0u, 0u}; }
        float ssq_[2]; f32x4v xr[2];
#pragma unroll
        for (int i = 0; i < 7; ++i) {
            f32x4v x;
            { const float c0 = __uint_as_float(c[i][0] << 16), c1 = __uint_as_float(c[i][0] & 0xffff0000u), c2 = __uint_as_float(c[i][1] << 16), c3 = __uint_as_float(c[i][1] & 0xffff0000u);
              const float p0 = __uint_as_float(pv[i][0] << 16), p1 = __uint_as_float(pv[i][0] & 0xffff0000u), p2 = __uint_as_float(pv[i][1] << 16), p3 = __uint_as_float(pv[i][1] & 0xffff0000u);
              x[0] = c0 + (p0 - c0) * mu[i][0]; x[1] = c1 + (p1 - c1) * mu[i][1]; x[2] = c2 + (p2 - c2) * mu[i][2]; x[3] = c3 + (p3 - c3) * mu[i][3]; }
            if (i == 2 || i == 3) { const f32x4v kk = (i == 2) ? kk0 : kk1; float q = 0.f;
#pragma unroll
                for (int e = 0; e < 4; ++e) { const float t = x[e] * kk[e]; q += t * t; }
                q += shfl_xor_t(q, 1); q += shfl_xor_t(q, 2); q += shfl_xor_t(q, 4); q += shfl_xor_t(q, 8); ssq_[i - 2] = q; }
            if (i == 6) {
                if (lane < 16) {
#pragma unroll
                    for (int e = 0; e < 4; ++e) x[e] = tanh_fast(x[e]);
                } else if (lane >= 32) {
#pragma unroll
                    for (int e = 0; e < 4; ++e) x[e] = sigmoidf_(x[e]);
                }
            }
            if (i < 2) xr[i] = x;
            else if (i < 4) {
                const f32x4v r_ = xr[i - 2]; u32x4v w4 = {pg8::cvt_pk_bf16(r_[0], x[0]), pg8::cvt_pk_bf16(r_[1], x[1]), pg8::cvt_pk_bf16(r_[2], x[2]), pg8::cvt_pk_bf16(r_[3], x[3])};
                *(u32x4v*)((unsigned*)A.r_s + (size_t)row * 512 + 256 * (i - 2) + 4 * lane) = w4;
            } else {
                u32x2v w; w[0] = pg8::cvt_pk_bf16(x[0], x[1]); w[1] = pg8::cvt_pk_bf16(x[2], x[3]);
                bf16* dst = (i < 6) ? A.v_s + (size_t)row * 512 + 256 * (i - 4) : A.lora_in + (size_t)row * 256;
                *(u32x2v*)(dst + 4 * lane) = w; }
        }
        if ((lane & 15) == 0) { A.nrm[(size_t)row * 8 + (lane >> 4)] = 1.f / fmaxf(sqrtf(ssq_[0]), 1e-12f); A.nrm[(size_t)row * 8 + 4 + (lane >> 4)] = 1.f / fmaxf(sqrtf(ssq_[1]), 1e-12f); }
    }
}
struct PostArgs { const bf16* y_raw; const bf16* v; const bf16* g; const float* bonus; const float* lnx_g; const float* lnx_b; bf16* y_a; };
__device__ __forceinline__ void unpack8(float (&o)[8], const u32x4v& w) {
#pragma unroll
    for (int j = 0; j < 4; ++j) { o[2 * j] = __uint_as_float(w[j] << 16); o[2 * j + 1] = __uint_as_float(w[j] & 0xffff0000u); } }
__device__ __forceinline__ float sum8lanes(float v) { v += shfl_xor_t(v, 1); v += shfl_xor_t(v, 2); v += shfl_xor_t(v, 4); return v; }
__device__ __forceinline__ void post_rows(const PostArgs& A, int gw_, int NGW_) {
    const int lane = opaque_tid() & 63, col = 8 * lane;
    float lg[8], lb[8];
#pragma unroll
    for (int e = 0; e < 8; ++e) { lg[e] = A.lnx_g[col + e]; lb[e] = A.lnx_b[col + e]; }
    for (int row = gw_; row < M; row += NGW_) {
        const size_t idx = (size_t)row * 512 + col;
        const u32x4v wy = *(const u32x4v*)(A.y_raw + idx), wv = *(const u32x4v*)(A.v + idx), wg = *(const u32x4v*)(A.g + idx);
        const float bonus = A.bonus[(size_t)row * 8 + (lane >> 3)];
        float y[8], v[8], g[8];
        unpack8(y, wy); unpack8(v, wv); unpack8(g, wg);
        float s = 0.f;
#pragma unroll
        for (int e = 0; e < 8; ++e) s += y[e];
        const float mean = sum8lanes(s) * (1.f / 64.f);
        float q = 0.f;
#pragma unroll
        for (int e = 0; e < 8; ++e) { y[e] -= mean; q += y[e] * y[e]; }
        const float rstd = rsqrtf(sum8lanes(q) * (1.f / 64.f) + LNX_EPS);
        u32x4v w;
#pragma unroll
        for (int j = 0; j < 4; ++j) { const float o0 = (y[2 * j] * rstd * lg[2 * j] + lb[2 * j] + bonus * v[2 * j]) * g[2 * j], o1 = (y[2 * j + 1] * rstd * lg[2 * j + 1] + lb[2 * j + 1] + bonus * v[2 * j + 1]) * g[2 * j + 1];
            w[j] = pg8::cvt_pk_bf16(o0, o1); }
        *(u32x4v*)(A.y_a + idx) = w;
    }
}
struct MemArgs { const bf16* proj_sm; const bf16* kv; const float* qg; bf16* y_m; };

constexpr int MA_KSTR = 272, MA_VSTR = 520;
constexpr int MA_KOFF = 0, MA_VOFF = 256 * MA_KSTR, MA_LDS = MA_VOFF + 128 * MA_VSTR;
__device__ __forceinline__ void mem_unit(LAS3 unsigned char* lds, const MemArgs& A, int b, int h, int u) {
    const int tid = opaque_tid(), lane = tid & 63, wave = __builtin_amdgcn_readfirstlane(tid >> 6), r32 = lane & 31, hh = lane >> 5;
    {
        const bf16* kvb = A.kv + (size_t)(b * MEM_LEN) * 1024 + h * 128;
#pragma unroll
        for (int i = 0; i < 8; ++i) { const int c = tid + 512 * i, row = c >> 4, c16 = c & 15;
            const u32x4v kw = *(const u32x4v*)(kvb + (size_t)row * 1024 + 8 * c16), vw = *(const u32x4v*)(kvb + (size_t)row * 1024 + 512 + 8 * c16);
            *(LAS3 u32x4v*)(lds + MA_KOFF + row * MA_KSTR + 16 * c16) = kw;
#pragma unroll
            for (int j = 0; j < 8; ++j) { const unsigned wv = vw[j >> 1]; const unsigned short e = (j & 1) ? (unsigned short)(wv >> 16) : (unsigned short)(wv & 0xffffu);
                *(LAS3 unsigned short*)(lds + MA_VOFF + (8 * c16 + j) * MA_VSTR + 2 * row) = e; } }
    }
    const size_t qrow = (size_t)b * SEQ + 256 * u + 32 * wave + r32;
    bf16x8v qf[8];
    {
        const bf16* qp = A.proj_sm + qrow * 2048 + 1536 + h * 128 + 8 * hh;
        u32x4v raw[8]; float ss = 0.f;
#pragma unroll
        for (int d0 = 0; d0 < 8; ++d0) { raw[d0] = *(const u32x4v*)(qp + 16 * d0);
#pragma unroll
            for (int j = 0; j < 4; ++j) { const float lo = __uint_as_float(raw[d0][j] << 16), hi = __uint_as_float(raw[d0][j] & 0xffff0000u); ss += lo * lo + hi * hi; } }
        { auto rr = __builtin_amdgcn_permlane32_swap(__float_as_uint(ss), __float_as_uint(ss), false, false); ss = __uint_as_float(rr[0]) + __uint_as_float(rr[1]); }
        const float sc = rsqrtf(ss * (1.f / 128.f) + NORM_EPS) * (0.08838834764831845f * 1.4426950408889634f);
#pragma unroll
        for (int d0 = 0; d0 < 8; ++d0) { const f32x4v g0 = *(const f32x4v*)(A.qg + 16 * d0 + 8 * hh), g1 = *(const f32x4v*)(A.qg + 16 * d0 + 8 * hh + 4);
            u32x4v w;
#pragma unroll
            for (int j = 0; j < 4; ++j) { const float lo = __uint_as_float(raw[d0][j] << 16), hi = __uint_as_float(raw[d0][j] & 0xffff0000u);
                const float gl = (j < 2) ? g0[2 * j] : g1[2 * j - 4], gh = (j < 2) ? g0[2 * j + 1] : g1[2 * j - 3]; w[j] = cvtpk_c(lo * sc * gl, hi * sc * gh); }
            qf[d0] = __builtin_bit_cast(bf16x8v, w); }
    }
    __syncthreads();
    f32x16v p[8];
#pragma unroll
    for (int t = 0; t < 8; ++t) {
#pragma unroll
        for (int i = 0; i < 16; ++i) p[t][i] = 0.f;
        asm volatile("" : "+v"(p[t]));
        const LAS3 unsigned char* kb = lds + MA_KOFF + (32 * t + r32) * MA_KSTR + 16 * hh;
#pragma unroll
        for (int d0 = 0; d0 < 8; ++d0) { const bf16x8v kf = *(const LAS3 bf16x8v*)(kb + 32 * d0); p[t] = __builtin_amdgcn_mfma_f32_32x32x16_bf16(kf, qf[d0], p[t], 0, 0, 0); }
    }
    float mx = -1e30f;
#pragma unroll
    for (int t = 0; t < 8; ++t)
#pragma unroll
        for (int i = 0; i < 16; ++i) mx = fmaxf(mx, p[t][i]);
    { auto rr = __builtin_amdgcn_permlane32_swap(__float_as_uint(mx), __float_as_uint(mx), false, false); mx = fmaxf(__uint_as_float(rr[0]), __uint_as_float(rr[1])); }
    float sm = 0.f;
#pragma unroll
    for (int t = 0; t < 8; ++t)
#pragma unroll
        for (int i = 0; i < 16; ++i) { const float e = __builtin_amdgcn_exp2f(p[t][i] - mx); p[t][i] = e; sm += e; }
    { auto rr = __builtin_amdgcn_permlane32_swap(__float_as_uint(sm), __float_as_uint(sm), false, false); sm = __uint_as_float(rr[0]) + __uint_as_float(rr[1]); }
    const float inv = 1.f / sm;
    f32x16v o[4];
#pragma unroll
    for (int db = 0; db < 4; ++db) {
#pragma unroll
        for (int i = 0; i < 16; ++i) o[db][i] = 0.f;
        asm volatile("" : "+v"(o[db])); }
    const LAS3 unsigned char* vb = lds + MA_VOFF + r32 * MA_VSTR + 8 * hh;
#pragma unroll
    for (int t = 0; t < 8; ++t)
#pragma unroll
        for (int s2 = 0; s2 < 2; ++s2) {
            u32x4v pw;
#pragma unroll
            for (int j = 0; j < 4; ++j) pw[j] = cvtpk_c(p[t][8 * s2 + 2 * j] * inv, p[t][8 * s2 + 2 * j + 1] * inv);
            const bf16x8v pa = __builtin_bit_cast(bf16x8v, pw);
            const int kvo = 2 * (32 * t + 16 * s2);
#pragma unroll
            for (int db = 0; db < 4; ++db) {
                const bf16x4v a0 = *(const LAS3 bf16x4v*)(vb + 32 * db * MA_VSTR + kvo), a1 = *(const LAS3 bf16x4v*)(vb + 32 * db * MA_VSTR + kvo + 16);
                const bf16x8v vf = (bf16x8v){a0[0], a0[1], a0[2], a0[3], a1[0], a1[1], a1[2], a1[3]};
                o[db] = __builtin_amdgcn_mfma_f32_32x32x16_bf16(pa, vf, o[db], 0, 0, 0);
            }
        }
    bf16* op = A.y_m + ((size_t)b * SEQ + 256 * u + 32 * wave) * 512 + h * 128 + r32;
#pragma unroll
    for (int r = 0; r < 16; ++r) { const int qq = (r & 3) + 8 * (r >> 2) + 4 * hh;
#pragma unroll
        for (int db = 0; db < 4; ++db) op[(size_t)qq * 512 + 32 * db] = f2bf(o[db][r]); }
}

__device__ __forceinline__ void ffn_fixup_chunks(const float* __restrict__ side, const float* __restrict__ cw, const float* __restrict__ cb, bf16* __restrict__ u, int vb, int G) {
    const int tidf = opaque_tid();
    for (int cid = vb; cid < M / 64; cid += G) {
        const bool first = ((cid * 64) % SEQ) == 0;
        for (int idx = tidf; idx < 2 * DFF; idx += 512) {
            const int rr = idx / DFF, ch = idx % DFF;
            float Gv = cb[ch], V = cb[DFF + ch];
#pragma unroll
            for (int i = 0; i < 3; ++i) {
                const int dt = 2 - i, q = rr - dt;
                float hg = 0.f, hv = 0.f;
                if (q >= 0) { const float* sp = side + (((size_t)cid * 4 + q) * 2) * DFF + ch; hg = sp[0]; hv = sp[DFF]; }
                else if (!first) { const float* sp = side + (((size_t)(cid - 1) * 4 + (4 + q)) * 2) * DFF + ch; hg = sp[0]; hv = sp[DFF]; }
                Gv += cw[i * DFF2 + ch] * hg; V += cw[i * DFF2 + DFF + ch] * hv;
            }
            u[(size_t)(cid * 64 + rr) * DFF + ch] = f2bf(Gv * sigmoidf_(Gv) * V);
        }
    }
}


#define XB_TMO      128
#define XB_XCNT(j)  (256  + 64 * (j))
#define XB_XSUB(j)  (1280 + 64 * (j))
#define XB_XGEN(j)  (2304 + 64 * (j))
#define XB_TOP      3328
#define XB_TOPGEN   3392
#define XCD_BAR_WORDS 3456
#define XB_SPIN_CAP (1u << 22)
__device__ __forceinline__ unsigned xb_ld(unsigned* p)              { return __hip_atomic_load(p, __ATOMIC_RELAXED, __HIP_MEMORY_SCOPE_AGENT); }
__device__ __forceinline__ unsigned xb_add(unsigned* p, unsigned v) { return __hip_atomic_fetch_add(p, v, __ATOMIC_RELAXED, __HIP_MEMORY_SCOPE_AGENT); }
__device__ __forceinline__ unsigned xb_xcc_id() { return (unsigned)__builtin_amdgcn_s_getreg((3 << 11) | 20) & 0xFu; }
#define XB_SPIN(cond, bar) do { unsigned _sp = 0; while (cond) { __builtin_amdgcn_s_sleep(1); \
    if ((++_sp & 255u) == 0u) { if (xb_ld(&(bar)[XB_TMO])) break; if (_sp > XB_SPIN_CAP) { atomicAdd(&(bar)[XB_TMO], 1u); break; } } } } while (0)
struct XcdBarrier { unsigned* bar; unsigned x; volatile LAS3 unsigned* st; };
__device__ __forceinline__ XcdBarrier xcd_barrier_post(unsigned* bar, volatile LAS3 unsigned* st) {
    XcdBarrier b; b.bar = bar; b.x = xb_xcc_id(); b.st = st;
    if (threadIdx.x == 0) (void)xb_add(&bar[XB_XCNT(b.x)], 1u);
    return b;
}
__device__ __forceinline__ void xcd_barrier_complete(unsigned* bar, unsigned x, unsigned& nloc, unsigned& nx) {
    const unsigned G = gridDim.x * gridDim.y * gridDim.z;
    unsigned sum, cnt, mine, sp = 0u;
    for (;;) {
        sum = 0u; cnt = 0u; mine = 0u;
#pragma unroll
        for (unsigned j = 0; j < 16; ++j) { const unsigned c = xb_ld(&bar[XB_XCNT(j)]); sum += c; cnt += (c > 0u) ? 1u : 0u; mine = (j == x) ? c : mine; }
        if (sum == G) break;
        __builtin_amdgcn_s_sleep(1);
        if ((++sp & 255u) == 0u) { if (xb_ld(&bar[XB_TMO])) break; if (sp > XB_SPIN_CAP) { atomicAdd(&bar[XB_TMO], 1u); break; } }
    }
    nloc = mine > 0u ? mine : 1u; nx = cnt > 0u ? cnt : 1u;
}
__device__ __forceinline__ void xcd_barrier(const XcdBarrier& b) {
    asm volatile("s_waitcnt vmcnt(0)" ::: "memory");
    __syncthreads();
    if (threadIdx.x == 0) {
        unsigned* bar = b.bar;
        __builtin_amdgcn_s_waitcnt(0);
        unsigned nloc = b.st[0], nx = b.st[1];
        if (nloc == 0u) { xcd_barrier_complete(bar, b.x, nloc, nx); b.st[0] = nloc; b.st[1] = nx; }
        const unsigned old = xb_add(&bar[XB_XSUB(b.x)], 1u);
        const unsigned gen = old / nloc;
        if (old + 1u == (gen + 1u) * nloc) {
            __builtin_amdgcn_fence(__ATOMIC_RELEASE, "agent");
            asm volatile("s_waitcnt vmcnt(0)" ::: "memory");
            const unsigned og = xb_add(&bar[XB_TOP], 1u);
            const unsigned target = (og / nx + 1u) * nx;
            if (og + 1u != target) XB_SPIN(xb_ld(&bar[XB_TOP]) < target, bar);
            __builtin_amdgcn_fence(__ATOMIC_ACQUIRE, "agent");
            asm volatile("s_waitcnt vmcnt(0)" ::: "memory");
            xb_add(&bar[XB_XGEN(b.x)], 1u);
            asm volatile("s_waitcnt vmcnt(0)" ::: "memory");
        } else {
            XB_SPIN(xb_ld(&bar[XB_XGEN(b.x)]) == gen, bar);
            asm volatile("buffer_inv sc0\n\ts_waitcnt vmcnt(0)" ::: "memory");
        }
    }
    __syncthreads();
}

constexpr int MEGA_LDS = 147456;
struct Params { const float* in[31]; float* out; unsigned char* wsp; int ph_lo, ph_hi; };
enum { PH_P0 = 0, PH_GEMMA, PH_SHIFT, PH_LORA, PH_VRES2, PH_SCAN, PH_SCAN2, PH_POST, PH_GEMMB, PH_ATTN, PH_GEMMC, PH_BRANCH, PH_WOUT, PH_UP, PH_FIX, PH_DOWN, PH_NCODES };
struct PhaseDesc { int code, layer; };
__device__ __constant__ const int kPhaseCode[28] = { PH_P0,
    PH_GEMMA, PH_SHIFT, PH_LORA, PH_SCAN, PH_SCAN2, PH_GEMMB, PH_ATTN, PH_GEMMC, PH_BRANCH, PH_WOUT, PH_UP, PH_FIX, PH_DOWN,
    PH_GEMMA, PH_SHIFT, PH_LORA, PH_VRES2, PH_SCAN, PH_SCAN2, PH_GEMMB, PH_ATTN, PH_GEMMC, PH_BRANCH, PH_WOUT, PH_UP, PH_FIX, PH_DOWN };
constexpr int N_PHASES = 28, L1_FIRST = 14;

#define WTJ(src, scale, dst, ldsrc, lddst, koff, K, N, mode) do { wt_job(src, scale, dst, ldsrc, lddst, koff, K, N, mode, (LAS3 float*)(lds + wave * 16384), vb * 8 + wave, G * 8, lane, rot_); rot_ += ((K) / 64) * ((N) / 32); } while (0)
#define WTJI(src, scale, dst, ldsrc, lddst, koff, K, N, mode) do { wt_job(src, scale, dst, ldsrc, lddst, koff, K, N, mode, (LAS3 float*)(lds + wave * 16384), (vb - 64) * 8 + wave, 192 * 8, lane, rot_); rot_ += ((K) / 64) * ((N) / 32); } while (0)
#define WTJX(b0, nb, src, scale, dst, ldsrc, lddst, koff, K, N, mode) do { wt_job(src, scale, dst, ldsrc, lddst, koff, K, N, mode, (LAS3 float*)(lds + wave * 16384), (vb - (b0)) * 8 + wave, (nb) * 8, lane, rot_); rot_ += ((K) / 64) * ((N) / 32); } while (0)
#define P_PROJ_R ((bf16*)(ws + RS(0)))
#define P_R_S ((bf16*)(ws + RS(4)))
#define P_BONUS ((float*)(ws))
#define P_K_S ((bf16*)(ws + RS(5)))
#define P_V_S ((l == 0) ? (bf16*)(ws + WS_VFIRST) : (bf16*)(ws + RS(6)))
#define P_LORA_IN ((bf16*)(ws + RS(7)))
#define P_LD ((unsigned short*)(ws + RS(0)))
#define P_A ((bf16*)(ws + RS(1)))
#define P_G ((bf16*)(ws + RS(2)))
#define P_T1 ((bf16*)(ws + RS(3)))
#define P_VP ((bf16*)(ws + RS(8)))
#define P_VUSE ((l == 0) ? (bf16*)(ws + WS_VFIRST) : (bf16*)(ws + RS(8)))
#define P_Y_RAW ((bf16*)(ws + RS(9)))
#define P_Y_A ((bf16*)(ws + RS(0)))
#define P_Y_B ((bf16*)(ws + RS(1)))
#define P_Y_M ((bf16*)(ws + RS(2)))
#define P_PROJ_SM ((bf16*)(ws + RS(3)))
#define P_GATES ((bf16*)(ws + RS(3)))
#define P_MERGED ((bf16*)xout)
#define P_XB2 ((bf16*)(ws + RS(0)))
#define P_U ((bf16*)(ws + RS(2)))
#define P_SIDE ((float*)(ws + RS(2) + 88 * MiB))
#define P_XIN ((l == 0) ? in[0] : (const float*)xout)
#define WinT ((bf16*)(ws + WS_WINT))
#define WupT ((bf16*)(ws + WS_WUPT))
#define WdnT ((bf16*)(ws + WS_WDNT))
#define WbrT ((bf16*)(ws + WS_WBRT))
#define WoutT ((bf16*)(ws + WS_WOUTT))
#define Wlora ((bf16*)(ws + WS_WLORA))
#define V1T ((bf16*)(ws + WS_V1T))
#define V2T ((bf16*)(ws + WS_V2T))
#define xbA ((bf16*)(ws + WS_XBA))
#define kvmem ((bf16*)(ws + WS_KVMEM))
#define ssq ((float*)(ws + WS_SSQ))
#define nrm ((float*)(ws + WS_NRM))
#define ssqm ((float*)(ws + WS_SSQM))
#define memb ((bf16*)(ws + RS(8)))
#define WkvT ((bf16*)(ws + RS(9)))
#define xout (P.out)
#define in (P.in + z0)
#define ws (P.wsp + z0)
#define gw (vb * 8 + wave)
#define lane (opaque_tid() & 63)
#define NGW (G * 8)
__global__ void __launch_bounds__(512, 2) mega(Params P) {
    extern __shared__ __attribute__((aligned(16))) unsigned char lds_dyn[];
    cooperative_groups::grid_group grid = cooperative_groups::this_grid();
    LAS3 unsigned char* lds = (LAS3 unsigned char*)lds_dyn;
    volatile LAS3 unsigned* bst = (volatile LAS3 unsigned*)(lds + MEGA_LDS - 16);
    if (threadIdx.x < 4) bst[threadIdx.x] = 0u;
    __syncthreads();
    (void)xcd_barrier_post((unsigned*)(P.wsp + WS_CTL), bst);
    for (int ph = P.ph_lo; ph < P.ph_hi; ++ph) {
        const int wave = __builtin_amdgcn_readfirstlane(opaque_tid() >> 6);
        int vb = blockIdx.x; asm volatile("" : "+s"(vb));
        int z0 = 0; asm volatile("" : "+s"(z0));
        constexpr int G = 256;
        const int code = kPhaseCode[ph], l = (ph >= L1_FIRST) ? 1 : 0;
#ifdef ONLY_PHASE
        if (code != ONLY_PHASE) continue;
#endif
        switch (code) {
#if !defined(ONLY_PHASE) || ONLY_PHASE == 0
        case PH_P0: {
            int rot_ = 0;
            WTJ(in[3], in[2], WinT, IN_COLS, D, 0, D, RWKV_COLS, 0);
            WTJ(in[6], nullptr, Wlora, 512, 256, 0, 64, 512, 0); WTJ(in[8], nullptr, Wlora + 512 * 256, 512, 256, 64, 64, 512, 0); WTJ(in[9], nullptr, Wlora + 1024 * 256, 512, 256, 128, 128, 512, 0);
            WTJ(in[21], in[20], WkvT, 1024, D, 0, D, 1024, 0); WTJ(in[21] + (size_t)D * 1024, in[20] + D, WkvT + (size_t)1024 * D, 1024, D, 0, D, 1024, 0);
            x_to_xb_rows(in[1], memb, ssqm, MEM_ROWS, gw, NGW, lane);
            x_to_xb_rows(in[0], xbA, ssq, M, gw, NGW, lane);
        } break;
#endif
#if !defined(ONLY_PHASE) || ONLY_PHASE == 1
        case PH_GEMMA: {
            pg8::gemm_phase<pg8::EpiRowScale, true, M, RWKV_COLS, D, D, D / 64>(lds, pg8::Gemm{xbA, xbA, xbA, WinT}, G, vb, pg8::EpiRowScale{P_PROJ_R, ssq, RWKV_COLS, 0});
            if (l == 1 && vb >= 192) {
                __syncthreads();
                int rot_ = 0;
                WTJX(192, 64, in[25] + (size_t)D * D, nullptr, WoutT, D, D, 0, D, D, 0);
            }
            if (l == 0) {
#pragma unroll 1
                for (int ll = 0; ll < 2; ++ll) { const int cc = (vb >= 192 + 32 * ll && vb < 224 + 32 * ll) ? vb - 192 - 32 * ll : -1;
                    pg8::gemm_phase<pg8::EpiRowScale, true, MEM_ROWS, 1024, D, D, D / 64>(lds, pg8::Gemm{memb, memb, memb, WkvT + (size_t)ll * 1024 * D}, 32, cc,
                                                           pg8::EpiRowScale{kvmem + (size_t)ll * MEM_ROWS * 1024, ssqm, 1024, 0}); }
            }
        } break;
#endif
#if !defined(ONLY_PHASE) || ONLY_PHASE == 2
        case PH_SHIFT: {
            shift_rows(ShiftArgs{P_PROJ_R, in[4] + l * RWKV_COLS, in[10] + l * 512, P_R_S, P_K_S, P_V_S, P_LORA_IN, nrm}, gw, NGW);
            if (l == 0) { memk_norm_rows(kvmem, in[23], gw, NGW, lane); memk_norm_rows(kvmem + (size_t)MEM_ROWS * 1024, in[23] + 128, gw, NGW, lane); }
        } break;
#endif
#if !defined(ONLY_PHASE) || ONLY_PHASE == 3
        case PH_LORA: {
            pg8::gemm_phase<pg8::EpiLora, true, M, 1536, 256, 256, 4>(lds, pg8::Gemm{P_LORA_IN, P_LORA_IN, P_LORA_IN, Wlora}, G, vb, pg8::EpiLora{P_LD, in[5] + l * 512, in[7] + l * 512});
            if (l == 0 && vb >= 128) {
                __syncthreads();
                int rot_ = 0;
                WTJX(128, 128, in[24], nullptr, WbrT, D, 1536, 0, 512, D, 0); WTJX(128, 128, in[24] + (size_t)512 * D, nullptr, WbrT, D, 1536, 512, 512, D, 0); WTJX(128, 128, in[24] + (size_t)2 * 512 * D, nullptr, WbrT, D, 1536, 1024, 512, D, 0);
            }
            if (l == 1) {
                pg8::gemm_phase<pg8::EpiRowScale, true, M, 256, 512, 512, 8>(lds, pg8::Gemm{P_V_S, P_V_S, P_V_S, V1T}, G, (vb + 128) % G, pg8::EpiRowScale{P_T1, nullptr, 256, 0}); }
        } break;
#endif
#if !defined(ONLY_PHASE) || ONLY_PHASE == 4
        case PH_VRES2: {
            pg8::gemm_phase<pg8::EpiVres, true, M, 512, 256, 256, 4>(lds, pg8::Gemm{P_T1, P_T1, P_T1, V2T}, G, vb, pg8::EpiVres{P_V_S, ((bf16*)(ws + WS_VFIRST)), in[15], P_VP});
        } break;
#endif
#if !defined(ONLY_PHASE) || ONLY_PHASE == 5
        case PH_SCAN: {
            cscan_produce(lds + wave * PS_BYTES, ScanArgs{P_R_S, P_K_S, P_VUSE, P_A, P_LD, nrm, in[10] + l * 512, in[11] + l * 512, P_Y_RAW, in[12] + l * 512, P_BONUS}, CsRec{(unsigned char*)xout, ws + RS(6), ws + RS(3)}, gw, NGW);
        } break;
#endif
#if !defined(ONLY_PHASE) || ONLY_PHASE == 15
        case PH_SCAN2: {
            if (vb < 64) cscan_consume(lds, ScanArgs{P_R_S, P_K_S, P_VUSE, P_A, P_LD, nrm, in[10] + l * 512, in[11] + l * 512, P_Y_RAW, in[12] + l * 512, P_BONUS}, CsRec{(unsigned char*)xout, ws + RS(6), ws + RS(3)}, vb);
            else {
                int rot_ = 0;
                WTJI(in[27] + (size_t)l * D * DFF2, in[26] + l * D, WupT, DFF2, D, 0, D, DFF2, 1);
                if (l == 0) WTJI(in[25], nullptr, WoutT, D, D, 0, D, D, 0);
                if (l == 0) {
                    WTJI(in[3] + RWKV_COLS, in[2], WinT + (size_t)RWKV_COLS * D, IN_COLS, D, 0, D, IN_COLS - RWKV_COLS, 0);
                    WTJI(in[3] + (size_t)D * IN_COLS, in[2] + D, WinT, IN_COLS, D, 0, D, RWKV_COLS, 0);
                    WTJI(in[6] + 64 * 512, nullptr, Wlora, 512, 256, 0, 64, 512, 0); WTJI(in[8] + 64 * 512, nullptr, Wlora + 512 * 256, 512, 256, 64, 64, 512, 0); WTJI(in[9] + 128 * 512, nullptr, Wlora + 1024 * 256, 512, 256, 128, 128, 512, 0);
                    WTJI(in[16], nullptr, V1T, 32, 512, 0, 512, 32, 0);
                    for (int idx = ((vb - 64) * 8 + wave) * 64 + lane; idx < 512 * 32; idx += 192 * 8 * 64) { const int n = idx >> 5, k = idx & 31; V2T[(size_t)n * 256 + k] = f2bf(in[17][(size_t)k * 512 + n]); }
                } else {
                    WTJI(in[3] + (size_t)D * IN_COLS + RWKV_COLS, in[2] + D, WinT + (size_t)RWKV_COLS * D, IN_COLS, D, 0, D, IN_COLS - RWKV_COLS, 0);
                }
            }
        } break;
#endif
#if !defined(ONLY_PHASE) || ONLY_PHASE == 6
        case PH_POST: {
            post_rows(PostArgs{P_Y_RAW, P_VUSE, P_G, P_BONUS, in[13] + l * 512, in[14] + l * 512, P_Y_A}, gw, NGW);
        } break;
#endif
#if !defined(ONLY_PHASE) || ONLY_PHASE == 7
        case PH_GEMMB: {
            post_rows(PostArgs{P_Y_RAW, P_VUSE, P_G, P_BONUS, in[13] + l * 512, in[14] + l * 512, P_Y_A}, gw, NGW);
            pg8::gemm_phase<pg8::EpiRowScale, true, M, 2048, D, D, D / 64>(lds, pg8::Gemm{xbA, xbA, xbA, WinT + (size_t)RWKV_COLS * D}, G, vb, pg8::EpiRowScale{P_PROJ_SM, ssq, 2048, 0});
        } break;
#endif
#if !defined(ONLY_PHASE) || ONLY_PHASE == 8
        case PH_ATTN: {
            const SbArgs sa{P_PROJ_SM, in[18] + l * 64, in[19] + l * 64, P_Y_B};
            const int bh = vb >> 2, pr = vb & 3;
            sb_unit(lds, sa, bh, 7 - pr);
            __syncthreads();
            sb_unit(lds, sa, bh, pr);
            __syncthreads();
            { const int pair = vb >> 3; mem_unit(lds, MemArgs{P_PROJ_SM, kvmem + (size_t)l * MEM_ROWS * 1024, in[22] + l * 128, P_Y_M}, pair >> 2, pair & 3, vb & 7); }
        } break;
#endif
#if !defined(ONLY_PHASE) || ONLY_PHASE == 9
        case PH_GEMMC: {
            pg8::gemm_phase<pg8::EpiGatesFrag, true, M, 3072, D, D, D / 64>(lds, pg8::Gemm{xbA, xbA, xbA, WinT + (size_t)3840 * D}, G, vb, pg8::EpiGatesFrag{P_GATES, ssq});
        } break;
#endif
#if !defined(ONLY_PHASE) || ONLY_PHASE == 10
        case PH_BRANCH: {
            pg8::gemm_phase<pg8::EpiGated, true, M, D, 1536, 512, 8>(lds, pg8::Gemm{P_Y_A, P_Y_B, P_Y_M, WbrT}, G, vb, pg8::EpiGated{P_GATES, P_MERGED});
        } break;
#endif
#if !defined(ONLY_PHASE) || ONLY_PHASE == 11
        case PH_WOUT: {
            pg8::gemm_phase<pg8::EpiResidual<true, false>, true, M, D, D, D, D / 64>(lds, pg8::Gemm{P_MERGED, P_MERGED, P_MERGED, WoutT}, G, vb, pg8::EpiResidual<true, false>{nullptr, xbA, nullptr, P_XB2, ssq});
        } break;
#endif
#if !defined(ONLY_PHASE) || ONLY_PHASE == 12
        case PH_UP: {
            pg8::gemm_phase<pg8::EpiConv, true, M, DFF2, D, D, D / 64>(lds, pg8::Gemm{P_XB2, P_XB2, P_XB2, WupT}, G, vb, pg8::EpiConv{ssq, in[28] + (size_t)l * 3 * DFF2, in[29] + (size_t)l * DFF2, P_U, P_SIDE});
            if (vb >= 128) {
                __syncthreads();
                int rot_ = 0;
                WTJX(128, 128, in[30] + (size_t)l * DFF * D, nullptr, WdnT, D, DFF, 0, DFF, D, 0);
                if (l == 0) {
                    WTJX(128, 128, in[24] + (size_t)3 * 512 * D, nullptr, WbrT, D, 1536, 0, 512, D, 0); WTJX(128, 128, in[24] + (size_t)4 * 512 * D, nullptr, WbrT, D, 1536, 512, 512, D, 0); WTJX(128, 128, in[24] + (size_t)5 * 512 * D, nullptr, WbrT, D, 1536, 1024, 512, D, 0); }
            }
        } break;
#endif
#if !defined(ONLY_PHASE) || ONLY_PHASE == 13
        case PH_FIX: {
            ffn_fixup_chunks(P_SIDE, in[28] + (size_t)l * 3 * DFF2, in[29] + (size_t)l * DFF2, P_U, vb, G);
        } break;
#endif
#if !defined(ONLY_PHASE) || ONLY_PHASE == 14
        case PH_DOWN: {
            if (l == 0) pg8::gemm_phase<pg8::EpiResidual<true, false>, true, M, D, DFF, DFF, DFF / 64>(lds, pg8::Gemm{P_U, P_U, P_U, WdnT}, G, vb, pg8::EpiResidual<true, false>{nullptr, P_XB2, nullptr, xbA, ssq});
            else        pg8::gemm_phase<pg8::EpiResidual<true, true>, true, M, D, DFF, DFF, DFF / 64>(lds, pg8::Gemm{P_U, P_U, P_U, WdnT}, G, vb, pg8::EpiResidual<true, true>{nullptr, P_XB2, xout, xbA, ssq});
        } break;
#endif
        default: break;
        }
        if (ph + 1 < P.ph_hi) { if (P.ph_hi > N_PHASES) grid.sync(); else { XcdBarrier xb_; xb_.bar = (unsigned*)(ws + WS_CTL); xb_.x = xb_xcc_id(); xb_.st = (volatile LAS3 unsigned*)(lds + MEGA_LDS - 16); xcd_barrier(xb_); } }
    }
}

#undef lane
#undef WinT
#undef WupT
#undef WdnT
#undef WbrT
#undef WoutT
#undef Wlora
#undef V1T
#undef V2T
#undef xbA
#undef kvmem
#undef ssq
#undef nrm
#undef ssqm
#undef memb
#undef WkvT
#undef xout
#undef in
#undef ws
#undef gw
#undef NGW
#ifndef MK_SPLIT
#define MK_SPLIT 0
#endif
extern "C" void kernel_launch(void* const* d_in, const int* in_sizes, int n_in, void* d_out, int out_size, void* d_ws, size_t ws_size, hipStream_t stream) {
    static int grid_blocks = 0;
    if (!grid_blocks) {
        if (n_in != 31 || ws_size < 256 * MiB) { fprintf(stderr, "kernel_launch: unexpected n_in %d / ws %zu\n", n_in, ws_size); grid_blocks = -1; return; }
        int dev = 0, cus = 0, per_cu = 0;
        (void)hipGetDevice(&dev); (void)hipDeviceGetAttribute(&cus, hipDeviceAttributeMultiprocessorCount, dev);
        (void)hipFuncSetAttribute((const void*)mega, hipFuncAttributeMaxDynamicSharedMemorySize, MEGA_LDS);
        (void)hipOccupancyMaxActiveBlocksPerMultiprocessor(&per_cu, (const void*)mega, 512, MEGA_LDS);
        grid_blocks = (per_cu >= 1 && cus >= 256) ? 256 : -1;
        if (grid_blocks != 256) fprintf(stderr, "kernel_launch: %d CUs, %d blocks/CU: this kernel needs a 256-CU device; nothing launched\n", cus, per_cu);
    }
    if (grid_blocks < 0) return;
    unsigned char* ws = (unsigned char*)d_ws;
    (void)hipMemsetAsync(ws + WS_WLORA, 0, 3 * MiB / 4 + MiB / 2 + 65536, stream);
    Params p{};
    for (int i = 0; i < 31; ++i) p.in[i] = (const float*)d_in[i];
    p.out = (float*)d_out; p.wsp = ws;
#if MK_SPLIT
    for (int ph = 0; ph < N_PHASES; ++ph) { p.ph_lo = ph; p.ph_hi = ph + 1; void* args[] = {(void*)&p};
        hipError_t e = hipLaunchCooperativeKernel((const void*)mega, dim3(grid_blocks), dim3(512), args, MEGA_LDS, stream);
        if (e != hipSuccess) { fprintf(stderr, "cooperative launch failed: %s\n", hipGetErrorString(e)); return; } }
#else
    p.ph_lo = 0; p.ph_hi = N_PHASES; void* args[] = {(void*)&p};
    hipError_t e = hipLaunchCooperativeKernel((const void*)mega, dim3(grid_blocks), dim3(512), args, MEGA_LDS, stream);
    if (e != hipSuccess) fprintf(stderr, "cooperative launch failed: %s (grid %d)\n", hipGetErrorString(e), grid_blocks);
#endif
}
```

Baseline: 1.781 ms.

## Rebalance phases, overlap LoRA GEMM with scan, double-buffer stick-breaking KV tiles

The LoRA GEMM is split so its gate third runs on idle blocks during the scan-consume phase, and the remaining columns are spread across the LoRA and VRES2 phases. The post-processing pass moves out of GEMMB back into its own phase. Stick-breaking attention gets double-buffered K/V LDS tiles and a rotating three-slot early-exit flag, which drops two barriers per KV step. Nontemporal loads and stores are added across several streaming reads, and the memory-attention V staging index is remapped. Weight-transpose jobs are reshuffled between phases, and workspace buffers are relocated to avoid conflicts. The extra phase adds a grid barrier, and the new flag protocol carries correctness risk.

```diff
diff --git a/kernel.hip b/kernel.hip
--- a/kernel.hip
+++ b/kernel.hip
@@ -239,9 +239,9 @@
 __device__ __forceinline__ unsigned pk_f16(float lo, float hi) { const _Float16 a = (_Float16)lo, b = (_Float16)hi; return (unsigned)__builtin_bit_cast(unsigned short, a) | ((unsigned)__builtin_bit_cast(unsigned short, b) << 16); }
 struct EpiLora {
     static constexpr bool PERM = true, HAS_HOOK = false;
-    unsigned short* base; const float* w0; const float* a0;
+    unsigned short* base; const float* w0; const float* a0; int k0;
     __device__ __forceinline__ void operator()(const f32x4 (&acc)[2][2][4][2], const Unit& u, int wr, int wc, int fr, int fq) const {
-        const int kind = u.pn >> 1;
+        const int kind = k0 + (u.pn >> 1);
         const int row0 = u.pm * BM + wr * 64 + fr, col0 = (u.pn & 1) * BM + wc * 32 + 8 * fq;
         unsigned short* O = base + (size_t)kind * ((size_t)16384 * 512);
         f32x4 bv[2][2];
@@ -315,7 +315,7 @@
                     f32x4 x0, x1;
                     if constexpr (XIN_BF16) { const u32x4 wv = xi[m][bj]; x0 = (f32x4){bfl(wv.x), bfh(wv.x), bfl(wv.y), bfh(wv.y)} + acc[ai][bj][m][0]; x1 = (f32x4){bfl(wv.z), bfh(wv.z), bfl(wv.w), bfh(wv.w)} + acc[ai][bj][m][1]; }
                     else { x0 = xf[m][bj][0] + acc[ai][bj][m][0]; x1 = xf[m][bj][1] + acc[ai][bj][m][1]; }
-                    if constexpr (WRITE_F32) { *(f32x4*)(xout + o) = x0; *(f32x4*)(xout + o + 4) = x1; }
+                    if constexpr (WRITE_F32) { __builtin_nontemporal_store(x0, (f32x4*)(xout + o)); __builtin_nontemporal_store(x1, (f32x4*)(xout + o + 4)); }
                     else {
                         s += ((x0[0] * x0[0] + x0[1] * x0[1]) + (x0[2] * x0[2] + x0[3] * x0[3])) + ((x1[0] * x1[0] + x1[1] * x1[1]) + (x1[2] * x1[2] + x1[3] * x1[3]));
                         u32x4 w; w.x = cvt_pk_bf16(x0[0], x0[1]); w.y = cvt_pk_bf16(x0[2], x0[3]); w.z = cvt_pk_bf16(x1[0], x1[1]); w.w = cvt_pk_bf16(x1[2], x1[3]); *(u32x4*)(xb + o) = w; } }
@@ -492,7 +492,7 @@
         const unsigned* prk = (const unsigned*)A.r_s + row0 * 512 + h * 64 + lane; const bf16* pa = A.a + row0 * 512 + h * 64 + lane;
         const unsigned short* pl = A.ld + row0 * 512 + h * 64 + lane; const float* pn = A.nrm + row0 * 8 + h;
 #pragma unroll
-        for (int s = 0; s < 16; ++s) { wrk[s] = prk[s * 512]; wa_[s] = pa[s * 512]; wl_[s] = pl[s * 512]; }
+        for (int s = 0; s < 16; ++s) { wrk[s] = __builtin_nontemporal_load(prk + s * 512); wa_[s] = __builtin_nontemporal_load(pa + s * 512); wl_[s] = __builtin_nontemporal_load(pl + s * 512); }
         rnv = pn[(lane & 15) * 8];
     };
     if (gw_ < CS_NITEM) load_raw(gw_);
@@ -624,8 +624,8 @@
         const int lt = tid - 256;
         u32x4v rg[4][CS_GRP][3]; u32x2v vg[4][CS_GRP];
 #define CS_LD(g_, S_) do { _Pragma("unroll") for (int k = 0; k < CS_GRP; ++k) { const int c_ = CS_GRP * (g_) + k; const unsigned char* rec_ = cs_rec(R, bh * CS_NCHUNK + c_); \
-            _Pragma("unroll") for (int i = 0; i < 3; ++i) rg[S_][k][i] = *(const u32x4v*)(rec_ + (lt + 256 * i) * 16); \
-            vg[S_][k] = *(const u32x2v*)(A.v + (rowbase + (size_t)c_ * 16 + (lt >> 4)) * 512 + h * 64 + 4 * (lt & 15)); } } while (0)
+            _Pragma("unroll") for (int i = 0; i < 3; ++i) rg[S_][k][i] = __builtin_nontemporal_load((const u32x4v*)(rec_ + (lt + 256 * i) * 16)); \
+            vg[S_][k] = __builtin_nontemporal_load((const u32x2v*)(A.v + (rowbase + (size_t)c_ * 16 + (lt >> 4)) * 512 + h * 64 + 4 * (lt & 15))); } } while (0)
 #define CS_ST(S_) do { _Pragma("unroll") for (int k = 0; k < CS_GRP; ++k) { LAS3 unsigned char* sl_ = lds + ((S_) * CS_GRP + k) * SL_BYTES; \
             _Pragma("unroll") for (int i = 0; i < 3; ++i) *(LAS3 u32x4v*)(sl_ + (lt + 256 * i) * 16) = rg[S_][k][i]; \
             const int s_ = lt >> 4, ch_ = 4 * (lt & 15); \
@@ -675,7 +675,8 @@
 typedef short bf16x8v __attribute__((ext_vector_type(8)));
 typedef short bf16x4v __attribute__((ext_vector_type(4)));
 constexpr int SB_KSTR = 144, SB_VSTR = 136;
-constexpr int SB_KOFF = 0, SB_VOFF = 64 * SB_KSTR, SB_LDS = SB_VOFF + 64 * SB_VSTR;
+constexpr int SB_KOFF = 0, SB_VOFF = 64 * SB_KSTR, SB_LDS = SB_VOFF + 64 * SB_VSTR, SB_BUF = 18432, SB_FLAG = 2 * SB_BUF;
+static_assert(SB_BUF >= SB_LDS && SB_BUF % 256 == 0, "sb buffers");
 typedef float f32x2c __attribute__((ext_vector_type(2))); typedef __bf16 bf16x2c __attribute__((ext_vector_type(2)));
 __device__ __forceinline__ unsigned cvtpk_c(float lo, float hi) { f32x2c v = {lo, hi}; bf16x2c b = __builtin_convertvector(v, bf16x2c); return __builtin_bit_cast(unsigned, b); }
 struct SbArgs { const bf16* proj_sm; const float* qg; const float* kg; bf16* y_b; };
@@ -705,7 +706,7 @@
     const f32x4v kg0 = *(const f32x4v*)(A.kg + 8 * sc8), kg1 = *(const f32x4v*)(A.kg + 8 * sc8 + 4);
     u32x4v gK, gV;
     auto stage_load = [&](int kt) { const bf16* kp = A.proj_sm + (rowbase + kt * 64 + skv) * 2048 + 512 + h * 64 + 8 * sc8; gK = *(const u32x4v*)kp; gV = *(const u32x4v*)(kp + 512); };
-    auto stage_store = [&]() {
+    auto stage_store = [&](int bo) {
         float x[8]; float ss = 0.f;
 #pragma unroll
         for (int j = 0; j < 8; ++j) { const unsigned w = gK[j >> 1]; x[j] = (j & 1) ? __uint_as_float(w & 0xffff0000u) : __uint_as_float(w << 16); ss += x[j] * x[j]; }
@@ -713,10 +714,10 @@
         const float sc = rsqrtf(ss * (1.f / 64.f) + NORM_EPS);
         u32x4v w; w[0] = cvtpk_c(x[0] * sc * kg0[0], x[1] * sc * kg0[1]); w[1] = cvtpk_c(x[2] * sc * kg0[2], x[3] * sc * kg0[3]);
         w[2] = cvtpk_c(x[4] * sc * kg1[0], x[5] * sc * kg1[1]); w[3] = cvtpk_c(x[6] * sc * kg1[2], x[7] * sc * kg1[3]);
-        *(LAS3 u32x4v*)(lds + SB_KOFF + skv * SB_KSTR + 16 * sc8) = w;
+        *(LAS3 u32x4v*)(lds + bo + SB_KOFF + skv * SB_KSTR + 16 * sc8) = w;
 #pragma unroll
         for (int j = 0; j < 8; ++j) { const unsigned wv = gV[j >> 1]; const unsigned short e = (j & 1) ? (unsigned short)(wv >> 16) : (unsigned short)(wv & 0xffffu);
-            *(LAS3 unsigned short*)(lds + SB_VOFF + (8 * sc8 + j) * SB_VSTR + 2 * skv) = e; }
+            *(LAS3 unsigned short*)(lds + bo + SB_VOFF + (8 * sc8 + j) * SB_VSTR + 2 * skv) = e; }
     };
     f32x16v o0, o1;
 #pragma unroll
@@ -724,20 +725,17 @@
     float R = 1.f;
     const int kt0 = 4 * u + 3;
     const int qmin = 256 * u + 32 * wave;
+    LAS3 unsigned* flagw = (LAS3 unsigned*)(lds + SB_FLAG);
+    if (tid < 3) flagw[tid] = (tid == kt0 % 3) ? 1u : 0u;
     stage_load(kt0);
+    bool mine = false;
     for (int kt = kt0; kt >= 0; --kt) {
-        const bool mine = __all(R == 0.f);
-        {
-            LAS3 unsigned* flagw = (LAS3 unsigned*)(lds + SB_LDS);
-            if (tid == 0) flagw[0] = 0u;
-            __syncthreads();
-            if (!mine && lane == 0) flagw[0] = 1u;
-            __syncthreads();
-            if (flagw[0] == 0u) break;
-        }
-        stage_store();
+        const int bo = (kt & 1) * SB_BUF;
+        stage_store(bo);
         if (kt > 0) stage_load(kt - 1);
         __syncthreads();
+        if (flagw[kt % 3] == 0u) break;
+        if (tid == 0) flagw[(kt + 1) % 3] = 0u;
         if (kt * 64 <= qmin + 31 && !mine) {
         f32x16v p0, p1;
         {
@@ -746,8 +744,8 @@
             for (int r = 0; r < 16; ++r) { const int kv = kb0 + (r & 3) + 8 * (r >> 2); p0[r] = (kv >= qrow) ? -1e30f : 0.f; p1[r] = (kv + 32 >= qrow) ? -1e30f : 0.f; }
         }
         asm volatile("" : "+v"(p0), "+v"(p1));
-        const LAS3 unsigned char* kb = lds + SB_KOFF + r32 * SB_KSTR + 16 * hh;
-        const LAS3 unsigned char* vb = lds + SB_VOFF + r32 * SB_VSTR + 8 * hh;
+        const LAS3 unsigned char* kb = lds + bo + SB_KOFF + r32 * SB_KSTR + 16 * hh;
+        const LAS3 unsigned char* vb = lds + bo + SB_VOFF + r32 * SB_VSTR + 8 * hh;
         {
             bf16x8v kf0[4], kf1[4];
 #pragma unroll
@@ -804,6 +802,8 @@
                 o1 = __builtin_amdgcn_mfma_f32_32x32x16_bf16(pa, vf1, o1, 0, 0, 0);
             }
         }
+        mine = __all(R == 0.f);
+        if (!mine && lane == 0) flagw[(kt + 2) % 3] = 1u;
     }
     bf16* op = A.y_b + (rowbase + 256 * u + 32 * wave) * 512 + h * 64 + r32;
 #pragma unroll
@@ -819,7 +819,7 @@
 #pragma unroll
         for (int i0 = 0; i0 < 32; i0 += 8) { float v[8], sv[8];
 #pragma unroll
-            for (int i = 0; i < 8; ++i) { v[i] = sp[(size_t)(2 * (i0 + i)) * ldsrc]; sv[i] = scale ? scale[k0 + 2 * (i0 + i) + (lane >> 5)] : 1.f; }
+            for (int i = 0; i < 8; ++i) { v[i] = __builtin_nontemporal_load(sp + (size_t)(2 * (i0 + i)) * ldsrc);       sv[i] = scale ? scale[k0 + 2 * (i0 + i) + (lane >> 5)] : 1.f; }
             asm volatile("" ::: "memory");
 #pragma unroll
             for (int i = 0; i < 8; ++i) scr[(2 * (i0 + i) + (lane >> 5)) * 33 + (lane & 31)] = v[i] * sv[i]; }
@@ -843,7 +843,7 @@
 #pragma unroll
         for (int b = 0; b < 2; ++b) { const int row = (row0 + b * NGW < rows) ? row0 + b * NGW : row0;
 #pragma unroll
-            for (int q = 0; q < 4; ++q) v[b][q] = *(const float4*)(x + (size_t)row * D + q * 256 + lane * 4); }
+            for (int q = 0; q < 4; ++q) { const f32x4v t_ = __builtin_nontemporal_load((const f32x4v*)(x + (size_t)row * D + q * 256 + lane * 4)); v[b][q] = make_float4(t_[0], t_[1], t_[2], t_[3]); } }
         asm volatile("" ::: "memory");
 #pragma unroll
         for (int b = 0; b < 2; ++b) { const int row = row0 + b * NGW;
@@ -878,7 +878,7 @@
         const bf16* cur = A.proj_r + (size_t)row * RWKV_COLS + 4 * lane;
         u32x2v c[7], pv[7];
 #pragma unroll
-        for (int i = 0; i < 7; ++i) { c[i] = *(const u32x2v*)(cur + 256 * i); pv[i] = has_prev ? *(const u32x2v*)(cur + 256 * i - RWKV_COLS) : (u32x2v){0u, 0u}; }
+        for (int i = 0; i < 7; ++i) { c[i] = __builtin_nontemporal_load((const u32x2v*)(cur + 256 * i)); pv[i] = has_prev ? __builtin_nontemporal_load((const u32x2v*)(cur + 256 * i - RWKV_COLS)) : (u32x2v){0u, 0u}; }
         float ssq_[2]; f32x4v xr[2];
 #pragma unroll
         for (int i = 0; i < 7; ++i) {
@@ -923,7 +923,7 @@
     for (int e = 0; e < 8; ++e) { lg[e] = A.lnx_g[col + e]; lb[e] = A.lnx_b[col + e]; }
     for (int row = gw_; row < M; row += NGW_) {
         const size_t idx = (size_t)row * 512 + col;
-        const u32x4v wy = *(const u32x4v*)(A.y_raw + idx), wv = *(const u32x4v*)(A.v + idx), wg = *(const u32x4v*)(A.g + idx);
+        const u32x4v wy = __builtin_nontemporal_load((const u32x4v*)(A.y_raw + idx)), wv = __builtin_nontemporal_load((const u32x4v*)(A.v + idx)), wg = __builtin_nontemporal_load((const u32x4v*)(A.g + idx));
         const float bonus = A.bonus[(size_t)row * 8 + (lane >> 3)];
         float y[8], v[8], g[8];
         unpack8(y, wy); unpack8(v, wv); unpack8(g, wg);
@@ -952,11 +952,12 @@
         const bf16* kvb = A.kv + (size_t)(b * MEM_LEN) * 1024 + h * 128;
 #pragma unroll
         for (int i = 0; i < 8; ++i) { const int c = tid + 512 * i, row = c >> 4, c16 = c & 15;
-            const u32x4v kw = *(const u32x4v*)(kvb + (size_t)row * 1024 + 8 * c16), vw = *(const u32x4v*)(kvb + (size_t)row * 1024 + 512 + 8 * c16);
+            const int combo = wave * 8 + i, vrow = 16 * (combo & 15) + (lane & 15), vc16 = 4 * (combo >> 4) + (lane >> 4);
+            const u32x4v kw = *(const u32x4v*)(kvb + (size_t)row * 1024 + 8 * c16), vw = *(const u32x4v*)(kvb + (size_t)vrow * 1024 + 512 + 8 * vc16);
             *(LAS3 u32x4v*)(lds + MA_KOFF + row * MA_KSTR + 16 * c16) = kw;
 #pragma unroll
             for (int j = 0; j < 8; ++j) { const unsigned wv = vw[j >> 1]; const unsigned short e = (j & 1) ? (unsigned short)(wv >> 16) : (unsigned short)(wv & 0xffffu);
-                *(LAS3 unsigned short*)(lds + MA_VOFF + (8 * c16 + j) * MA_VSTR + 2 * row) = e; } }
+                *(LAS3 unsigned short*)(lds + MA_VOFF + (8 * vc16 + j) * MA_VSTR + 2 * vrow) = e; } }
     }
     const size_t qrow = (size_t)b * SEQ + 256 * u + 32 * wave + r32;
     bf16x8v qf[8];
@@ -1116,20 +1117,20 @@
 struct Params { const float* in[31]; float* out; unsigned char* wsp; int ph_lo, ph_hi; };
 enum { PH_P0 = 0, PH_GEMMA, PH_SHIFT, PH_LORA, PH_VRES2, PH_SCAN, PH_SCAN2, PH_POST, PH_GEMMB, PH_ATTN, PH_GEMMC, PH_BRANCH, PH_WOUT, PH_UP, PH_FIX, PH_DOWN, PH_NCODES };
 struct PhaseDesc { int code, layer; };
-__device__ __constant__ const int kPhaseCode[28] = { PH_P0,
-    PH_GEMMA, PH_SHIFT, PH_LORA, PH_SCAN, PH_SCAN2, PH_GEMMB, PH_ATTN, PH_GEMMC, PH_BRANCH, PH_WOUT, PH_UP, PH_FIX, PH_DOWN,
-    PH_GEMMA, PH_SHIFT, PH_LORA, PH_VRES2, PH_SCAN, PH_SCAN2, PH_GEMMB, PH_ATTN, PH_GEMMC, PH_BRANCH, PH_WOUT, PH_UP, PH_FIX, PH_DOWN };
-constexpr int N_PHASES = 28, L1_FIRST = 14;
+__device__ __constant__ const int kPhaseCode[30] = { PH_P0,
+    PH_GEMMA, PH_SHIFT, PH_LORA, PH_SCAN, PH_SCAN2, PH_POST, PH_GEMMB, PH_ATTN, PH_GEMMC, PH_BRANCH, PH_WOUT, PH_UP, PH_FIX, PH_DOWN,
+    PH_GEMMA, PH_SHIFT, PH_LORA, PH_VRES2, PH_SCAN, PH_SCAN2, PH_POST, PH_GEMMB, PH_ATTN, PH_GEMMC, PH_BRANCH, PH_WOUT, PH_UP, PH_FIX, PH_DOWN };
+constexpr int N_PHASES = 30, L1_FIRST = 15;
 
 #define WTJ(src, scale, dst, ldsrc, lddst, koff, K, N, mode) do { wt_job(src, scale, dst, ldsrc, lddst, koff, K, N, mode, (LAS3 float*)(lds + wave * 16384), vb * 8 + wave, G * 8, lane, rot_); rot_ += ((K) / 64) * ((N) / 32); } while (0)
 #define WTJI(src, scale, dst, ldsrc, lddst, koff, K, N, mode) do { wt_job(src, scale, dst, ldsrc, lddst, koff, K, N, mode, (LAS3 float*)(lds + wave * 16384), (vb - 64) * 8 + wave, 192 * 8, lane, rot_); rot_ += ((K) / 64) * ((N) / 32); } while (0)
 #define WTJX(b0, nb, src, scale, dst, ldsrc, lddst, koff, K, N, mode) do { wt_job(src, scale, dst, ldsrc, lddst, koff, K, N, mode, (LAS3 float*)(lds + wave * 16384), (vb - (b0)) * 8 + wave, (nb) * 8, lane, rot_); rot_ += ((K) / 64) * ((N) / 32); } while (0)
 #define P_PROJ_R ((bf16*)(ws + RS(0)))
 #define P_R_S ((bf16*)(ws + RS(4)))
-#define P_BONUS ((float*)(ws))
+#define P_BONUS ((float*)(ws + RS(3) + MiB))
 #define P_K_S ((bf16*)(ws + RS(5)))
 #define P_V_S ((l == 0) ? (bf16*)(ws + WS_VFIRST) : (bf16*)(ws + RS(6)))
-#define P_LORA_IN ((bf16*)(ws + RS(7)))
+#define P_LORA_IN ((bf16*)(ws + RS(3) + 8 * MiB))
 #define P_LD ((unsigned short*)(ws + RS(0)))
 #define P_A ((bf16*)(ws + RS(1)))
 #define P_G ((bf16*)(ws + RS(2)))
@@ -1220,12 +1221,9 @@
 #endif
 #if !defined(ONLY_PHASE) || ONLY_PHASE == 3
         case PH_LORA: {
-            pg8::gemm_phase<pg8::EpiLora, true, M, 1536, 256, 256, 4>(lds, pg8::Gemm{P_LORA_IN, P_LORA_IN, P_LORA_IN, Wlora}, G, vb, pg8::EpiLora{P_LD, in[5] + l * 512, in[7] + l * 512});
-            if (l == 0 && vb >= 128) {
-                __syncthreads();
-                int rot_ = 0;
-                WTJX(128, 128, in[24], nullptr, WbrT, D, 1536, 0, 512, D, 0); WTJX(128, 128, in[24] + (size_t)512 * D, nullptr, WbrT, D, 1536, 512, 512, D, 0); WTJX(128, 128, in[24] + (size_t)2 * 512 * D, nullptr, WbrT, D, 1536, 1024, 512, D, 0);
-            }
+            {
+                const int cc = (l == 0) ? vb : ((vb < 128) ? vb : ((vb >= 192) ? vb - 64 : -1));
+                pg8::gemm_phase<pg8::EpiLora, true, M, 1024, 256, 256, 4>(lds, pg8::Gemm{P_LORA_IN, P_LORA_IN, P_LORA_IN, Wlora}, G, cc, pg8::EpiLora{P_LD, in[5] + l * 512, in[7] + l * 512, 0}); }
             if (l == 1) {
                 pg8::gemm_phase<pg8::EpiRowScale, true, M, 256, 512, 512, 8>(lds, pg8::Gemm{P_V_S, P_V_S, P_V_S, V1T}, G, (vb + 128) % G, pg8::EpiRowScale{P_T1, nullptr, 256, 0}); }
         } break;
@@ -1233,6 +1231,7 @@
 #if !defined(ONLY_PHASE) || ONLY_PHASE == 4
         case PH_VRES2: {
             pg8::gemm_phase<pg8::EpiVres, true, M, 512, 256, 256, 4>(lds, pg8::Gemm{P_T1, P_T1, P_T1, V2T}, G, vb, pg8::EpiVres{P_V_S, ((bf16*)(ws + WS_VFIRST)), in[15], P_VP});
+            pg8::gemm_phase<pg8::EpiLora, true, M, 1024, 256, 256, 4>(lds, pg8::Gemm{P_LORA_IN, P_LORA_IN, P_LORA_IN, Wlora}, G, (vb >= 128 && vb < 192) ? vb + 64 : -1, pg8::EpiLora{P_LD, in[5] + l * 512, in[7] + l * 512, 0});
         } break;
 #endif
 #if !defined(ONLY_PHASE) || ONLY_PHASE == 5
@@ -1244,13 +1243,16 @@
         case PH_SCAN2: {
             if (vb < 64) cscan_consume(lds, ScanArgs{P_R_S, P_K_S, P_VUSE, P_A, P_LD, nrm, in[10] + l * 512, in[11] + l * 512, P_Y_RAW, in[12] + l * 512, P_BONUS}, CsRec{(unsigned char*)xout, ws + RS(6), ws + RS(3)}, vb);
             else {
+                pg8::gemm_phase<pg8::EpiLora, true, M, 512, 256, 256, 4>(lds, pg8::Gemm{P_LORA_IN, P_LORA_IN, P_LORA_IN, Wlora + (size_t)1024 * 256}, 192, vb - 64, pg8::EpiLora{P_LD, in[5] + l * 512, in[7] + l * 512, 2});
+                __syncthreads();
                 int rot_ = 0;
+                if (l == 0) { WTJI(in[24], nullptr, WbrT, D, 1536, 0, 512, D, 0); WTJI(in[24] + (size_t)512 * D, nullptr, WbrT, D, 1536, 512, 512, D, 0); WTJI(in[24] + (size_t)2 * 512 * D, nullptr, WbrT, D, 1536, 1024, 512, D, 0); }
                 WTJI(in[27] + (size_t)l * D * DFF2, in[26] + l * D, WupT, DFF2, D, 0, D, DFF2, 1);
                 if (l == 0) WTJI(in[25], nullptr, WoutT, D, D, 0, D, D, 0);
                 if (l == 0) {
                     WTJI(in[3] + RWKV_COLS, in[2], WinT + (size_t)RWKV_COLS * D, IN_COLS, D, 0, D, IN_COLS - RWKV_COLS, 0);
                     WTJI(in[3] + (size_t)D * IN_COLS, in[2] + D, WinT, IN_COLS, D, 0, D, RWKV_COLS, 0);
-                    WTJI(in[6] + 64 * 512, nullptr, Wlora, 512, 256, 0, 64, 512, 0); WTJI(in[8] + 64 * 512, nullptr, Wlora + 512 * 256, 512, 256, 64, 64, 512, 0); WTJI(in[9] + 128 * 512, nullptr, Wlora + 1024 * 256, 512, 256, 128, 128, 512, 0);
+                    WTJI(in[6] + 64 * 512, nullptr, Wlora, 512, 256, 0, 64, 512, 0); WTJI(in[8] + 64 * 512, nullptr, Wlora + 512 * 256, 512, 256, 64, 64, 512, 0);
                     WTJI(in[16], nullptr, V1T, 32, 512, 0, 512, 32, 0);
                     for (int idx = ((vb - 64) * 8 + wave) * 64 + lane; idx < 512 * 32; idx += 192 * 8 * 64) { const int n = idx >> 5, k = idx & 31; V2T[(size_t)n * 256 + k] = f2bf(in[17][(size_t)k * 512 + n]); }
                 } else {
@@ -1266,7 +1268,6 @@
 #endif
 #if !defined(ONLY_PHASE) || ONLY_PHASE == 7
         case PH_GEMMB: {
-            post_rows(PostArgs{P_Y_RAW, P_VUSE, P_G, P_BONUS, in[13] + l * 512, in[14] + l * 512, P_Y_A}, gw, NGW);
             pg8::gemm_phase<pg8::EpiRowScale, true, M, 2048, D, D, D / 64>(lds, pg8::Gemm{xbA, xbA, xbA, WinT + (size_t)RWKV_COLS * D}, G, vb, pg8::EpiRowScale{P_PROJ_SM, ssq, 2048, 0});
         } break;
 #endif
@@ -1304,6 +1305,7 @@
                 int rot_ = 0;
                 WTJX(128, 128, in[30] + (size_t)l * DFF * D, nullptr, WdnT, D, DFF, 0, DFF, D, 0);
                 if (l == 0) {
+                    WTJX(128, 128, in[9] + 128 * 512, nullptr, Wlora + 1024 * 256, 512, 256, 128, 128, 512, 0);
                     WTJX(128, 128, in[24] + (size_t)3 * 512 * D, nullptr, WbrT, D, 1536, 0, 512, D, 0); WTJX(128, 128, in[24] + (size_t)4 * 512 * D, nullptr, WbrT, D, 1536, 512, 512, D, 0); WTJX(128, 128, in[24] + (size_t)5 * 512 * D, nullptr, WbrT, D, 1536, 1024, 512, D, 0); }
             }
         } break;
```

Measured after the change: 1.667 ms. 1.07x faster.
